# Kernel optimization log

Hardware: AMD Instinct MI355X
Metric: run time of the kernel (lower is better)

The kernel has to match this reference:

```python
"""Two-layer hybrid streaming encoder trunk: one inference step serving two request groups that share every weight.

Layer 0 (even): Mamba-2 SSD (grouped B/C heads, causal depthwise conv on x/B/C, SiLU-gated RMSNorm, chunked scan) in parallel with a short gated convolution mixer (y = B * conv3(C * h)). Both draw from ONE combined input projection, and their outputs are concatenated into ONE output projection.
Layer 1 (odd): Griffin/Hawk recurrent block (GeLU gate branch, width-4 causal conv, RG-LRU via associative scan).
Every layer: pre-RMSNorm mixer + residual, then pre-RMSNorm gated ConvFFN (causal depthwise width-3 conv before the activation) + residual. One final RMSNorm.

Inputs:
  x_prompt (BATCH, SEQ, D_MODEL)            first SEQ frames of BATCH new streams (zero history)
  x_sample (DEC_BATCH, DEC_SEQ, D_MODEL)    next DEC_SEQ frames of DEC_BATCH running streams
  state_ssd_conv (DEC_BATCH, SSD_CONV-1, SSD_CONV_DIM)   last rows of SSD conv input
  state_ssd      (DEC_BATCH, SSD_HEADS, SSD_HEAD_DIM, SSD_STATE)
  state_sconv    (DEC_BATCH, SC_CONV-1, SC_WIDTH)        last rows of short-conv input (C*h)
  state_lru_conv (DEC_BATCH, LRU_CONV-1, LRU_WIDTH)      last rows of RG-LRU conv input
  state_lru      (DEC_BATCH, LRU_WIDTH)
  state_ffn_conv (DEPTH, DEC_BATCH, FFN_CONV-1, D_FF)    last up-projected (gate-branch) rows per layer
  followed by the weights.
Output tuple:
  (y_prompt (BATCH,SEQ,D_MODEL), y_sample (DEC_BATCH,DEC_SEQ,D_MODEL),
   p_ssd_conv (BATCH,3,SSD_CONV_DIM), p_ssd (BATCH,H,P,N), p_sconv (BATCH,2,SC_WIDTH),
   p_lru_conv (BATCH,3,LRU_WIDTH), p_lru (BATCH,LRU_WIDTH), p_ffn_conv (DEPTH,BATCH,2,D_FF),
   s_ssd_conv, s_ssd, s_sconv, s_lru_conv, s_lru, s_ffn_conv  (same layouts, leading DEC_BATCH))
"""
import jax, jax.numpy as jnp
from jax import lax
import numpy as np

D_MODEL = 1024
BATCH = 16
SEQ = 4096
DEPTH = 2
DEC_BATCH = 8
DEC_SEQ = 64

CHUNK = 64
EPS = 1e-6
SSD_HEADS = 16
SSD_HEAD_DIM = 64
SSD_INNER = SSD_HEADS * SSD_HEAD_DIM
SSD_GROUPS = 2
SSD_STATE = 128
SSD_CONV = 4
SSD_CONV_DIM = SSD_INNER + 2 * SSD_GROUPS * SSD_STATE
SC_WIDTH = 1024
SC_CONV = 3
AB_PROJ = SSD_INNER + SSD_CONV_DIM + SSD_HEADS + 3 * SC_WIDTH
AB_OUT = SSD_INNER + SC_WIDTH
LRU_WIDTH = 1024
LRU_HEADS = 4
LRU_BW = LRU_WIDTH // LRU_HEADS
LRU_CONV = 4
LRU_C = 8.0
D_FF = 2816
FFN_CONV = 3


def rmsnorm(x, g):
    xf = x.astype(jnp.float32)
    y = xf * lax.rsqrt(jnp.mean(xf * xf, axis=-1, keepdims=True) + EPS)
    return (y * g.astype(jnp.float32)).astype(x.dtype)


def causal_dwconv(x, w, b, buf):
    """x (B,L,C), w (K,C), b (C,), buf (B,K-1,C) previous inputs -> (y (B,L,C), new buf)."""
    K = w.shape[0]
    L = x.shape[1]
    xp = jnp.concatenate([buf.astype(x.dtype), x], axis=1)
    y = b + sum(xp[:, k:k + L] * w[k] for k in range(K))
    return y, xp[:, L:]


def ssd_scan(x, dt, A, Bm, Cm, h0):
    """Chunked SSD, exact per-token recurrence h_t = exp(dt_t A) h_{t-1} + dt_t B_t x_t^T, y_t = C_t h_t.
    x (b,L,H,P), dt (b,L,H), A (H,), Bm/Cm (b,L,G,N), h0 (b,H,P,N); all float32."""
    b, L, H, P = x.shape
    G, N = Bm.shape[2], Bm.shape[3]
    K = H // G
    cl = CHUNK if L % CHUNK == 0 else L
    nc = L // cl
    X = (x * dt[..., None]).reshape(b, nc, cl, G, K, P)
    dA = (dt * A).reshape(b, nc, cl, G, K)
    Bc = Bm.reshape(b, nc, cl, G, N)
    Cc = Cm.reshape(b, nc, cl, G, N)
    At = jnp.moveaxis(jnp.cumsum(dA, axis=2), 2, -1)
    mask = jnp.tril(jnp.ones((cl, cl), dtype=bool))
    seg = At[..., :, None] - At[..., None, :]
    Lmat = jnp.where(mask, jnp.exp(jnp.where(mask, seg, 0.0)), 0.0)
    CB = jnp.einsum('bclgn,bcsgn->bcgls', Cc, Bc)
    y_diag = jnp.einsum('bcgls,bcgkls,bcsgkp->bclgkp', CB, Lmat, X)
    decay_states = jnp.exp(At[..., -1:] - At)
    states = jnp.einsum('bclgn,bcgkl,bclgkp->bcgkpn', Bc, decay_states, X)
    chunk_decay = jnp.exp(At[..., -1])

    def step(h, inp):
        dec, s = inp
        return dec[..., None, None] * h + s, h

    h_fin, h_enter = lax.scan(step, h0.reshape(b, G, K, P, N),
                              (jnp.moveaxis(chunk_decay, 1, 0), jnp.moveaxis(states, 1, 0)))
    h_enter = jnp.moveaxis(h_enter, 0, 1)
    y_off = jnp.einsum('bclgn,bcgkpn,bcgkl->bclgkp', Cc, h_enter, jnp.exp(At))
    y = (y_diag + y_off).reshape(b, L, H, P)
    return y, h_fin.reshape(b, H, P, N)


def mixer_ab(h, st_conv, st_ssd, st_sc, w_in, conv_w, conv_b, dt_bias, a_log, d_skip, gnorm,
             sc_conv_w, sc_conv_b, w_out):
    b, L, _ = h.shape
    dtype = h.dtype
    proj = h @ w_in
    s1 = SSD_INNER
    s2 = s1 + SSD_CONV_DIM
    s3 = s2 + SSD_HEADS
    s4 = s3 + SC_WIDTH
    s5 = s4 + SC_WIDTH
    z, xbc, dt_raw = proj[..., :s1], proj[..., s1:s2], proj[..., s2:s3]
    g_b, g_c, sh = proj[..., s3:s4], proj[..., s4:s5], proj[..., s5:]
    xbc, new_conv = causal_dwconv(xbc, conv_w, conv_b, st_conv)
    xbc = jax.nn.silu(xbc).astype(jnp.float32)
    gn = SSD_GROUPS * SSD_STATE
    xs = xbc[..., :SSD_INNER].reshape(b, L, SSD_HEADS, SSD_HEAD_DIM)
    Bm = xbc[..., SSD_INNER:SSD_INNER + gn].reshape(b, L, SSD_GROUPS, SSD_STATE)
    Cm = xbc[..., SSD_INNER + gn:].reshape(b, L, SSD_GROUPS, SSD_STATE)
    dt = jax.nn.softplus(dt_raw.astype(jnp.float32) + dt_bias.astype(jnp.float32))
    A = -jnp.exp(a_log.astype(jnp.float32))
    y, new_ssd = ssd_scan(xs, dt, A, Bm, Cm, st_ssd.astype(jnp.float32))
    y = (y + d_skip.astype(jnp.float32)[:, None] * xs).reshape(b, L, SSD_INNER)
    y = rmsnorm((y * jax.nn.silu(z.astype(jnp.float32))), gnorm).astype(dtype)
    u, new_sc = causal_dwconv(g_c * sh, sc_conv_w, sc_conv_b, st_sc)
    ysc = g_b * u
    out = jnp.concatenate([y, ysc], axis=-1) @ w_out
    return out, new_conv, new_ssd.astype(dtype), new_sc


def mixer_c(h, st_conv, st_lru, w_in, conv_w, conv_b, wa, ba, wx, bx, lam, w_out):
    b, L, _ = h.shape
    dtype = h.dtype
    proj = h @ w_in
    gate, xb = proj[..., :LRU_WIDTH], proj[..., LRU_WIDTH:]
    xb, new_conv = causal_dwconv(xb, conv_w, conv_b, st_conv)
    xh = xb.reshape(b, L, LRU_HEADS, LRU_BW)
    r = jax.nn.sigmoid(jnp.einsum('blhi,hij->blhj', xh, wa) + ba).reshape(b, L, LRU_WIDTH)
    i = jax.nn.sigmoid(jnp.einsum('blhi,hij->blhj', xh, wx) + bx).reshape(b, L, LRU_WIDTH)
    log_a = -LRU_C * r.astype(jnp.float32) * jax.nn.softplus(-lam.astype(jnp.float32))
    a = jnp.exp(log_a)
    mult = jnp.sqrt(-jnp.expm1(2.0 * log_a))
    u = mult * (i * xb).astype(jnp.float32)
    u = u.at[:, 0].add(a[:, 0] * st_lru.astype(jnp.float32))

    def comb(left, right):
        a1, b1 = left
        a2, b2 = right
        return a1 * a2, a2 * b1 + b2

    _, hs = lax.associative_scan(comb, (a, u), axis=1)
    out = (jax.nn.gelu(gate) * hs.astype(dtype)) @ w_out
    return out, new_conv, hs[:, -1].astype(dtype)


def conv_ffn(h, st, w_in, conv_w, conv_b, w_out):
    gu = h @ w_in
    g, u = gu[..., :D_FF], gu[..., D_FF:]
    g, new_st = causal_dwconv(g, conv_w, conv_b, st)
    return (jax.nn.gelu(g) * u) @ w_out, new_st


def setup_inputs(seed: int = 0) -> dict:
    key = jax.random.key(seed)
    it = iter(list(jax.random.split(key, 48)))
    f32 = jnp.float32

    def nrm(shape, s):
        return jax.random.normal(next(it), shape, f32) * s

    def uni(shape, lo, hi):
        return jax.random.uniform(next(it), shape, f32, lo, hi)

    dt0 = jnp.exp(uni((SSD_HEADS,), float(np.log(1e-3)), float(np.log(1e-1))))
    a0 = uni((LRU_WIDTH,), 0.9, 0.999)
    return {
        "x_prompt": nrm((BATCH, SEQ, D_MODEL), 1.0),
        "x_sample": nrm((DEC_BATCH, DEC_SEQ, D_MODEL), 1.0),
        "state_ssd_conv": nrm((DEC_BATCH, SSD_CONV - 1, SSD_CONV_DIM), 1.0),
        "state_ssd": nrm((DEC_BATCH, SSD_HEADS, SSD_HEAD_DIM, SSD_STATE), 0.1),
        "state_sconv": nrm((DEC_BATCH, SC_CONV - 1, SC_WIDTH), 1.0),
        "state_lru_conv": nrm((DEC_BATCH, LRU_CONV - 1, LRU_WIDTH), 1.0),
        "state_lru": nrm((DEC_BATCH, LRU_WIDTH), 0.5),
        "state_ffn_conv": nrm((DEPTH, DEC_BATCH, FFN_CONV - 1, D_FF), 1.0),
        "norm_mix": 1.0 + nrm((DEPTH, D_MODEL), 0.02),
        "norm_ffn": 1.0 + nrm((DEPTH, D_MODEL), 0.02),
        "norm_final": 1.0 + nrm((D_MODEL,), 0.02),
        "ab_w_in": nrm((D_MODEL, AB_PROJ), D_MODEL ** -0.5),
        "ssd_conv_w": nrm((SSD_CONV, SSD_CONV_DIM), SSD_CONV ** -0.5),
        "ssd_conv_b": nrm((SSD_CONV_DIM,), 0.02),
        "ssd_dt_bias": dt0 + jnp.log(-jnp.expm1(-dt0)),
        "ssd_a_log": jnp.log(uni((SSD_HEADS,), 1.0, 16.0)),
        "ssd_d": 1.0 + nrm((SSD_HEADS,), 0.1),
        "ssd_norm": 1.0 + nrm((SSD_INNER,), 0.02),
        "sc_conv_w": nrm((SC_CONV, SC_WIDTH), SC_CONV ** -0.5),
        "sc_conv_b": nrm((SC_WIDTH,), 0.02),
        "ab_w_out": nrm((AB_OUT, D_MODEL), AB_OUT ** -0.5),
        "lru_w_in": nrm((D_MODEL, 2 * LRU_WIDTH), D_MODEL ** -0.5),
        "lru_conv_w": nrm((LRU_CONV, LRU_WIDTH), LRU_CONV ** -0.5),
        "lru_conv_b": nrm((LRU_WIDTH,), 0.02),
        "lru_wa": nrm((LRU_HEADS, LRU_BW, LRU_BW), LRU_BW ** -0.5),
        "lru_ba": nrm((LRU_HEADS, LRU_BW), 0.02),
        "lru_wx": nrm((LRU_HEADS, LRU_BW, LRU_BW), LRU_BW ** -0.5),
        "lru_bx": nrm((LRU_HEADS, LRU_BW), 0.02),
        "lru_lambda": jnp.log(a0) - jnp.log1p(-a0),
        "lru_w_out": nrm((LRU_WIDTH, D_MODEL), LRU_WIDTH ** -0.5),
        "ffn_w_in": nrm((DEPTH, D_MODEL, 2 * D_FF), D_MODEL ** -0.5),
        "ffn_conv_w": nrm((DEPTH, FFN_CONV, D_FF), FFN_CONV ** -0.5),
        "ffn_conv_b": nrm((DEPTH, D_FF), 0.02),
        "ffn_w_out": nrm((DEPTH, D_FF, D_MODEL), D_FF ** -0.5),
    }


def reference(x_prompt, x_sample, state_ssd_conv, state_ssd, state_sconv, state_lru_conv, state_lru,
              state_ffn_conv, norm_mix, norm_ffn, norm_final, ab_w_in, ssd_conv_w, ssd_conv_b,
              ssd_dt_bias, ssd_a_log, ssd_d, ssd_norm, sc_conv_w, sc_conv_b, ab_w_out, lru_w_in,
              lru_conv_w, lru_conv_b, lru_wa, lru_ba, lru_wx, lru_bx, lru_lambda, lru_w_out,
              ffn_w_in, ffn_conv_w, ffn_conv_b, ffn_w_out):

    def run(x, s_ssd_conv, s_ssd, s_sc, s_lru_conv, s_lru, s_ffn):
        ffn_new = []
        for l in range(DEPTH):
            hn = rmsnorm(x, norm_mix[l])
            if l % 2 == 0:
                m, n_ssd_conv, n_ssd, n_sc = mixer_ab(
                    hn, s_ssd_conv, s_ssd, s_sc, ab_w_in, ssd_conv_w, ssd_conv_b, ssd_dt_bias,
                    ssd_a_log, ssd_d, ssd_norm, sc_conv_w, sc_conv_b, ab_w_out)
            else:
                m, n_lru_conv, n_lru = mixer_c(
                    hn, s_lru_conv, s_lru, lru_w_in, lru_conv_w, lru_conv_b, lru_wa, lru_ba,
                    lru_wx, lru_bx, lru_lambda, lru_w_out)
            x = x + m
            f, nf = conv_ffn(rmsnorm(x, norm_ffn[l]), s_ffn[l], ffn_w_in[l], ffn_conv_w[l],
                             ffn_conv_b[l], ffn_w_out[l])
            x = x + f
            ffn_new.append(nf)
        return (rmsnorm(x, norm_final), n_ssd_conv, n_ssd, n_sc, n_lru_conv, n_lru,
                jnp.stack(ffn_new, axis=0))

    bp = x_prompt.shape[0]
    dtp = x_prompt.dtype
    y_prompt, p_ssd_conv, p_ssd, p_sconv, p_lru_conv, p_lru, p_ffn_conv = run(
        x_prompt,
        jnp.zeros((bp, SSD_CONV - 1, SSD_CONV_DIM), dtp),
        jnp.zeros((bp, SSD_HEADS, SSD_HEAD_DIM, SSD_STATE), dtp),
        jnp.zeros((bp, SC_CONV - 1, SC_WIDTH), dtp),
        jnp.zeros((bp, LRU_CONV - 1, LRU_WIDTH), dtp),
        jnp.zeros((bp, LRU_WIDTH), dtp),
        jnp.zeros((DEPTH, bp, FFN_CONV - 1, D_FF), dtp))
    y_sample, s_ssd_conv, s_ssd, s_sconv, s_lru_conv, s_lru, s_ffn_conv = run(
        x_sample, state_ssd_conv, state_ssd, state_sconv, state_lru_conv, state_lru,
        state_ffn_conv)
    return (y_prompt, y_sample, p_ssd_conv, p_ssd, p_sconv, p_lru_conv, p_lru, p_ffn_conv,
            s_ssd_conv, s_ssd, s_sconv, s_lru_conv, s_lru, s_ffn_conv)
```

## Files before the change

### kernel.hip

```cpp
#include <hip/hip_runtime.h>
#include <hip/hip_cooperative_groups.h>
#include <cstdio>
namespace cg = cooperative_groups;

#define LAS __attribute__((address_space(3)))
typedef unsigned short bf16_t;
typedef short bf16x8 __attribute__((ext_vector_type(8)));
typedef float f32x4 __attribute__((ext_vector_type(4)));
typedef unsigned u32x4 __attribute__((ext_vector_type(4)));
typedef unsigned u32x2 __attribute__((ext_vector_type(2)));

constexpr int TP = 65536;
constexpr int TS = 512;
constexpr int T = TP + TS;
constexpr int DM = 1024;
constexpr int DFF = 2816;
constexpr int XBC = 1536;
constexpr int N1 = 5888;
constexpr float EPS = 1e-6f;
constexpr int NTHREADS = 512;
constexpr int LDS_BYTES = 131072 + 4096;

constexpr size_t O_Y = 0;
constexpr size_t O_P_SSDCONV = (size_t)T * DM;
constexpr size_t O_P_SSD = O_P_SSDCONV + 16 * 3 * XBC;
constexpr size_t O_P_SCONV = O_P_SSD + (size_t)16 * 16 * 64 * 128;
constexpr size_t O_P_LRUCONV = O_P_SCONV + 16 * 2 * 1024;
constexpr size_t O_P_LRU = O_P_LRUCONV + 16 * 3 * 1024;
constexpr size_t O_P_FFNCONV = O_P_LRU + 16 * 1024;
constexpr size_t O_S_SSDCONV = O_P_FFNCONV + 2 * 16 * 2 * DFF;
constexpr size_t O_S_SSD = O_S_SSDCONV + 8 * 3 * XBC;
constexpr size_t O_S_SCONV = O_S_SSD + (size_t)8 * 16 * 64 * 128;
constexpr size_t O_S_LRUCONV = O_S_SCONV + 8 * 2 * 1024;
constexpr size_t O_S_LRU = O_S_LRUCONV + 8 * 3 * 1024;
constexpr size_t O_S_FFNCONV = O_S_LRU + 8 * 1024;
constexpr size_t O_END = O_S_FFNCONV + 2 * 8 * 2 * DFF;

constexpr size_t al256(size_t x) { return (x + 255) & ~(size_t)255; }
constexpr size_t WS_W1 = 0;
constexpr size_t WS_W2 = WS_W1 + (size_t)N1 * 1024 * 2;
constexpr size_t WS_W3 = WS_W2 + (size_t)1024 * 2048 * 2;
constexpr size_t WS_W4 = WS_W3 + (size_t)2 * 5632 * 1024 * 2;
constexpr size_t WS_W5 = WS_W4 + (size_t)2 * 1024 * 2816 * 2;
constexpr size_t WS_W6 = WS_W5 + (size_t)2048 * 1024 * 2;
constexpr size_t WS_W7 = WS_W6 + (size_t)2048 * 256 * 2;
constexpr size_t WS_SP = WS_W7 + (size_t)1024 * 1024 * 2;
constexpr size_t WS_SSQ = WS_SP + 4096;
constexpr size_t WS_SL = al256(WS_SSQ + (size_t)T * 4);
constexpr size_t WS_HH = WS_SL + (size_t)1032 * 1024 * 4;
constexpr size_t WS_CIN = WS_HH + (size_t)1032 * 1024 * 4;
constexpr size_t WS_XN = al256(WS_CIN + (size_t)1032 * 1024 * 4);
constexpr size_t WS_ARENA = al256(WS_XN + (size_t)T * 1024 * 2);
constexpr size_t WS_A2 = WS_ARENA;
constexpr size_t WS_XBCP = WS_A2 + (size_t)T * 2048 * 2;
constexpr size_t WS_XBCA = WS_XBCP + (size_t)T * XBC * 2;
constexpr size_t WS_V = WS_XBCA + (size_t)T * XBC * 2;
constexpr size_t WS_DT = WS_V + (size_t)T * 1024 * 2;
constexpr size_t WS_END0 = WS_DT + (size_t)T * 16 * 4;
constexpr size_t WS_GP = WS_ARENA;
constexpr size_t WS_U = WS_GP + (size_t)T * DFF * 2;
constexpr size_t WS_END1 = WS_U + (size_t)T * DFF * 2;
constexpr size_t WS_GATE = WS_ARENA;
constexpr size_t WS_XBP = WS_GATE + (size_t)T * 1024 * 2;
constexpr size_t WS_XBC2 = WS_XBP + (size_t)T * 1024 * 2;
constexpr size_t WS_LA = WS_XBC2 + (size_t)T * 1024 * 2;
constexpr size_t WS_UU = WS_LA + (size_t)T * 1024 * 2;
constexpr size_t WS_END2 = WS_UU + (size_t)T * 1024 * 2;
constexpr size_t WS_NEED = WS_END0 > WS_END1 ? (WS_END0 > WS_END2 ? WS_END0 : WS_END2) : (WS_END1 > WS_END2 ? WS_END1 : WS_END2);

struct Params {
    const float* ptr[36];
};
__device__ __forceinline__ const float* IN(const Params& p, int i) { asm volatile("" : "+s"(i)); return p.ptr[i]; }
#define P_OUT(p) ((float*)IN(p, 34))
#define P_WS(p) ((unsigned char*)IN(p, 35))
enum { I_XP = 0, I_XS, I_ST_SSDCONV, I_ST_SSD, I_ST_SCONV, I_ST_LRUCONV, I_ST_LRU, I_ST_FFNCONV, I_NORM_MIX, I_NORM_FFN, I_NORM_FINAL,
       I_AB_WIN, I_SSD_CONVW, I_SSD_CONVB, I_DT_BIAS, I_A_LOG, I_SSD_D, I_SSD_NORM, I_SC_CONVW, I_SC_CONVB, I_AB_WOUT, I_LRU_WIN,
       I_LRU_CONVW, I_LRU_CONVB, I_LRU_WA, I_LRU_BA, I_LRU_WX, I_LRU_BX, I_LRU_LAMBDA, I_LRU_WOUT, I_FFN_WIN, I_FFN_CONVW, I_FFN_CONVB, I_FFN_WOUT };

struct Ctx { int bid, nblk, tid; };
__device__ __forceinline__ unsigned cvt_pk_bf16(float lo, float hi) { unsigned r; asm("v_cvt_pk_bf16_f32 %0, %1, %2" : "=v"(r) : "v"(lo), "v"(hi)); return r; }
__device__ __forceinline__ float bf_lo(unsigned w) { return __uint_as_float(w << 16); }
__device__ __forceinline__ float bf_hi(unsigned w) { return __uint_as_float(w & 0xffff0000u); }
__device__ __forceinline__ float sigmoidf_(float x) { return 1.0f / (1.0f + __expf(-x)); }
__device__ __forceinline__ float siluf_(float x) { return x / (1.0f + __expf(-x)); }
__device__ __forceinline__ float geluf_(float x) { const float u = 1.5957691216f * (x + 0.044715f * x * x * x); return x / (1.0f + __expf(-u)); }
__device__ __forceinline__ float softplusf_(float x) { return fmaxf(x, 0.0f) + log1pf(__expf(-fabsf(x))); }
__device__ __forceinline__ void unpack8(const u32x4 w, float (&f)[8]) {
    f[0] = bf_lo(w.x); f[1] = bf_hi(w.x); f[2] = bf_lo(w.y); f[3] = bf_hi(w.y); f[4] = bf_lo(w.z); f[5] = bf_hi(w.z); f[6] = bf_lo(w.w); f[7] = bf_hi(w.w);
}
__device__ __forceinline__ u32x4 pack8(const float (&f)[8]) {
    u32x4 w; w.x = cvt_pk_bf16(f[0], f[1]); w.y = cvt_pk_bf16(f[2], f[3]); w.z = cvt_pk_bf16(f[4], f[5]); w.w = cvt_pk_bf16(f[6], f[7]); return w;
}
__device__ __forceinline__ u32x4 pack44(const f32x4 a, const f32x4 b) {
    u32x4 w; w.x = cvt_pk_bf16(a[0], a[1]); w.y = cvt_pk_bf16(a[2], a[3]); w.z = cvt_pk_bf16(b[0], b[1]); w.w = cvt_pk_bf16(b[2], b[3]); return w;
}

constexpr int BM = 256, BK = 64, HALF = 128, HTB = HALF * BK * 2, NXCD = 8, WGM = 8;
__device__ __forceinline__ int lds_byte(int r, int c) { const int st = (r >> 4) * 2 + (c >> 5), rr = r & 15, cc = c & 31, ob = rr * 64 + cc * 2; return st * 1024 + (ob ^ (((ob >> 9) & 1) << 5)); }
__device__ __forceinline__ void stage_rc(int b, int& R, int& C) { const int st = b / 1024, sb = b % 1024, swz = sb ^ (((sb >> 9) & 1) << 5); R = (st >> 1) * 16 + swz / 64; C = (st & 1) * 32 + (swz % 64) / 2; }
__device__ __forceinline__ int perm32(int rho) { const int n = rho >> 4, i = rho & 15; return 8 * (i >> 2) + 4 * n + (i & 3); }

struct Unit { int pm, pn; };
struct Gemm { const bf16_t* A; const bf16_t* Bt; int M, N, K, lda, a_shift, a_koff; };

struct StaticOrder {
    int nM, nN, nwg, G, c;
    __device__ void init(int M, int N, int G_, int c_) { nM = M / BM; nN = N / BM; nwg = nM * nN; G = G_; c = c_; }
    __device__ bool next(int i, Unit& u) const {
        const long L = (long)i * G + c; if (L >= nwg) return false;
        int wgid = (int)L; { const int q = nwg / NXCD, r = nwg % NXCD, xcd = wgid % NXCD, off = wgid / NXCD; wgid = (xcd < r ? xcd * (q + 1) : r * (q + 1) + (xcd - r) * q) + off; }
        const int nig = WGM * nN, gid = wgid / nig, fm = gid * WGM, gsz = (nM - fm) < WGM ? (nM - fm) : WGM;
        u.pm = fm + ((wgid % nig) % gsz); u.pn = (wgid % nig) / gsz; return true;
    }
};

template <class Epi, bool MIDSCALE>
__device__ __forceinline__ void gemm_phase(const Ctx cx, LAS unsigned char* lds, const Gemm g, const Epi& E, const float* ssq) {
    const int tid = cx.tid, wid = __builtin_amdgcn_readfirstlane(tid >> 6), lane = tid & 63, wr = wid >> 2, wc = wid & 3, fr = lane & 15, fq = lane >> 4;
    int K_ = g.K; asm volatile("" : "+s"(K_));
    const int K = K_, nt = K / BK;
    StaticOrder S; S.init(g.M, g.N, cx.nblk, cx.bid);
    unsigned voffA[2], voffB[2];
#pragma unroll
    for (int i = 0; i < 2; ++i) { int R, C; stage_rc(tid * 16 + i * 8192, R, C); const int Rb = Epi::PERM ? ((R & ~31) + perm32(R & 31)) : R;
        voffA[i] = (unsigned)(R * g.lda + C) * 2u; voffB[i] = (unsigned)(Rb * K + C) * 2u; }
    const size_t kstep = (size_t)(BK * 2);
    const size_t hsA = (size_t)HALF * g.lda * 2, hsB = (size_t)HALF * K * 2;
    const size_t tsA = 2 * hsA, tsB = 2 * hsB;
    const unsigned ldsw = (unsigned)wid * 1024u;
    const int aoff = lds_byte(wr * 64 + fr, fq * 8), boff = lds_byte(wc * 32 + fr, fq * 8);
#define SA_(b, h) (((b) * 2 + (h)) * HTB)
#define SB_(b, h) ((4 + (b) * 2 + (h)) * HTB)
#define STAGE_(bufoff, gbase, voff) do { _Pragma("unroll") for (int _i = 0; _i < 2; ++_i) \
        __builtin_amdgcn_global_load_lds((const unsigned*)((const char*)(gbase) + (voff)[_i]), (LAS unsigned*)(lds + (bufoff) + ldsw + _i * 8192), 16, 0, 0); } while (0)
#define LDA_(dst, b, h) do { _Pragma("unroll") for (int m = 0; m < 4; ++m) _Pragma("unroll") for (int k = 0; k < 2; ++k) dst[m][k] = *(const LAS bf16x8*)(lds + SA_(b, h) + aoff + m * 2048 + k * 1024); } while (0)
#define LDB_(dst, b, h) do { _Pragma("unroll") for (int n = 0; n < 2; ++n) _Pragma("unroll") for (int k = 0; k < 2; ++k) dst[n][k] = *(const LAS bf16x8*)(lds + SB_(b, h) + boff + n * 2048 + k * 1024); } while (0)
#define MMA_(ai, bj, At, Bt) do { __builtin_amdgcn_s_setprio(1); _Pragma("unroll") for (int m = 0; m < 4; ++m) _Pragma("unroll") for (int n = 0; n < 2; ++n) _Pragma("unroll") for (int k = 0; k < 2; ++k) \
        acc[ai][bj][m][n] = __builtin_amdgcn_mfma_f32_16x16x32_bf16(Bt[n][k], At[m][k], acc[ai][bj][m][n], 0, 0, 0); __builtin_amdgcn_s_setprio(0); } while (0)
#define WAIT_V_(n) asm volatile("s_waitcnt vmcnt(" #n ")" ::: "memory")
#define WAIT_L_(n) asm volatile("s_waitcnt lgkmcnt(" #n ")" ::: "memory")
#define BAR_ __builtin_amdgcn_s_barrier()
#define SCHED_ __builtin_amdgcn_sched_barrier(0)
    Unit cur, nxt; int ui = 0;
    if (!S.next(0, cur)) return;
    f32x4 acc[2][2][4][2];
#pragma unroll
    for (int a = 0; a < 2; ++a)
#pragma unroll
        for (int b = 0; b < 2; ++b)
#pragma unroll
            for (int m = 0; m < 4; ++m)
#pragma unroll
                for (int n = 0; n < 2; ++n) acc[a][b][m][n] = (f32x4){0.f, 0.f, 0.f, 0.f};
    bf16x8 At[4][2], B0[2][2], B1[2][2];
    const char* cA = (const char*)g.A + (size_t)cur.pm * tsA + (size_t)((cur.pn >> g.a_shift) * g.a_koff) * 2;
    const char* cB = (const char*)g.Bt + (size_t)cur.pn * tsB;
    STAGE_(SB_(0, 0), cB, voffB); STAGE_(SA_(0, 0), cA, voffA); STAGE_(SB_(0, 1), cB + hsB, voffB); STAGE_(SA_(0, 1), cA + hsA, voffA);
    if (wr == 1) BAR_;
    WAIT_V_(4); BAR_;
    STAGE_(SB_(1, 0), cB + kstep, voffB); STAGE_(SA_(1, 0), cA + kstep, voffA); STAGE_(SB_(1, 1), cB + hsB + kstep, voffB);
    WAIT_V_(6); BAR_;
    for (;;) {
        const bool has_next = S.next(ui + 1, nxt);
        const char* nA = has_next ? (const char*)g.A + (size_t)nxt.pm * tsA + (size_t)((nxt.pn >> g.a_shift) * g.a_koff) * 2 : cA;
        const char* nB = has_next ? (const char*)g.Bt + (size_t)nxt.pn * tsB : cB;
        for (int t = 0; t < nt; t += 2) {
            const bool last = (t == nt - 2);
            const char* a1 = cA + (size_t)(t + 1) * kstep;
            const char* a2 = last ? nA : cA + (size_t)(t + 2) * kstep; const char* b2 = last ? nB : cB + (size_t)(t + 2) * kstep;
            const char* a3 = a2 + kstep; const char* b3 = b2 + kstep;
            if (MIDSCALE && t == 16) {
                int rb = cur.pm * BM + wr * 64 + fr; asm volatile("" : "+v"(rb));
#pragma unroll
                for (int ai = 0; ai < 2; ++ai)
#pragma unroll
                    for (int m = 0; m < 4; ++m) {
                        const float sc = rsqrtf(ssq[rb + ai * HALF + m * 16] * (1.0f / 1024.0f) + EPS);
#pragma unroll
                        for (int bj = 0; bj < 2; ++bj)
#pragma unroll
                            for (int n = 0; n < 2; ++n) acc[ai][bj][m][n] *= sc;
                    }
            }
            LDB_(B0, 0, 0); SCHED_; LDA_(At, 0, 0); STAGE_(SA_(1, 1), a1 + hsA, voffA);
            WAIT_L_(8); BAR_; WAIT_L_(0); MMA_(0, 0, At, B0); BAR_; SCHED_;
            LDB_(B1, 0, 1); STAGE_(SB_(0, 0), b2, voffB);
            BAR_; WAIT_L_(0); MMA_(0, 1, At, B1); BAR_;
            LDA_(At, 0, 1); STAGE_(SA_(0, 0), a2, voffA);
            BAR_; WAIT_L_(0); MMA_(1, 0, At, B0); BAR_; SCHED_;
            STAGE_(SB_(0, 1), b2 + hsB, voffB);
            WAIT_V_(6); BAR_; MMA_(1, 1, At, B1); BAR_;
            LDB_(B0, 1, 0); SCHED_; LDA_(At, 1, 0); STAGE_(SA_(0, 1), a2 + hsA, voffA);
            WAIT_L_(8); BAR_; WAIT_L_(0); MMA_(0, 0, At, B0); BAR_; SCHED_;
            LDB_(B1, 1, 1); STAGE_(SB_(1, 0), b3, voffB);
            BAR_; WAIT_L_(0); MMA_(0, 1, At, B1); BAR_;
            LDA_(At, 1, 1); STAGE_(SA_(1, 0), a3, voffA);
            BAR_; WAIT_L_(0); MMA_(1, 0, At, B0); BAR_; SCHED_;
            STAGE_(SB_(1, 1), b3 + hsB, voffB);
            WAIT_V_(6); BAR_; MMA_(1, 1, At, B1); BAR_;
        }
        E(acc, cur, wr, wc, fr, fq);
        if (!has_next) break;
#pragma unroll
        for (int a = 0; a < 2; ++a)
#pragma unroll
            for (int b = 0; b < 2; ++b)
#pragma unroll
                for (int m = 0; m < 4; ++m)
#pragma unroll
                    for (int n = 0; n < 2; ++n) acc[a][b][m][n] = (f32x4){0.f, 0.f, 0.f, 0.f};
        cur = nxt; cA = nA; cB = nB; ++ui;
    }
    WAIT_V_(0);
    if (wr == 0) BAR_;
    BAR_;
#undef SA_
#undef SB_
#undef STAGE_
#undef LDA_
#undef LDB_
#undef MMA_
}

struct EpiG1 {
    static constexpr bool PERM = true;
    bf16_t* A2; bf16_t* XBCP; bf16_t* V; float* DT; const float* dt_bias;
    __device__ __forceinline__ void operator()(const f32x4 (&acc)[2][2][4][2], const Unit& u, int wr, int wc, int fr, int fq) const {
        const int row0 = u.pm * BM + wr * 64 + fr, lc = wc * 32 + 8 * fq;
        if (u.pn < 14) {
            bf16_t* base; int ld, colt;
            if (u.pn < 4) { base = A2; ld = 2048; colt = u.pn * 256; }
            else if (u.pn < 10) { base = XBCP; ld = XBC; colt = (u.pn - 4) * 256; }
            else { base = A2; ld = 2048; colt = 1024 + (u.pn - 10) * 256; }
#pragma unroll
            for (int ai = 0; ai < 2; ++ai)
#pragma unroll
                for (int m = 0; m < 4; ++m) { bf16_t* rowp = base + (size_t)(row0 + ai * HALF + m * 16) * ld + colt + lc;
#pragma unroll
                    for (int bj = 0; bj < 2; ++bj) *(u32x4*)(rowp + bj * HALF) = pack44(acc[ai][bj][m][0], acc[ai][bj][m][1]); }
        } else if (u.pn < 22) {
            const int ch0 = (u.pn - 14) * 128 + lc;
#pragma unroll
            for (int ai = 0; ai < 2; ++ai)
#pragma unroll
                for (int m = 0; m < 4; ++m) { bf16_t* rowp = V + (size_t)(row0 + ai * HALF + m * 16) * 1024 + ch0;
                    *(u32x4*)rowp = pack44(acc[ai][0][m][0] * acc[ai][1][m][0], acc[ai][0][m][1] * acc[ai][1][m][1]); }
        } else {
            if (wc == 0 && fq < 2) {
                const f32x4 b0 = *(const f32x4*)(dt_bias + 8 * fq), b1 = *(const f32x4*)(dt_bias + 8 * fq + 4);
#pragma unroll
                for (int ai = 0; ai < 2; ++ai)
#pragma unroll
                    for (int m = 0; m < 4; ++m) { float* rowp = DT + (size_t)(row0 + ai * HALF + m * 16) * 16 + 8 * fq;
                        f32x4 v0 = acc[ai][0][m][0] + b0, v1 = acc[ai][0][m][1] + b1;
#pragma unroll
                        for (int j = 0; j < 4; ++j) { v0[j] = softplusf_(v0[j]); v1[j] = softplusf_(v1[j]); }
                        *(f32x4*)rowp = v0; *(f32x4*)(rowp + 4) = v1; }
            }
        }
    }
};
struct EpiRes {
    static constexpr bool PERM = false;
    const float* xp; const float* xs; float* out;
    __device__ __forceinline__ void operator()(const f32x4 (&acc)[2][2][4][2], const Unit& u, int wr, int wc, int fr, int fq) const {
        const int row0 = u.pm * BM + wr * 64 + fr, col0 = u.pn * BM + wc * 32 + 4 * fq;
#pragma unroll
        for (int ai = 0; ai < 2; ++ai)
#pragma unroll
            for (int m = 0; m < 4; ++m) { const int row = row0 + ai * HALF + m * 16;
                const float* src = row < TP ? xp + (size_t)row * DM : xs + (size_t)(row - TP) * DM;
                float* dstp = out + (size_t)row * DM + col0;
#pragma unroll
                for (int bj = 0; bj < 2; ++bj)
#pragma unroll
                    for (int n = 0; n < 2; ++n) *(f32x4*)(dstp + bj * HALF + n * 16) = *(const f32x4*)(src + col0 + bj * HALF + n * 16) + acc[ai][bj][m][n]; }
    }
};
struct EpiFfnIn {
    static constexpr bool PERM = true;
    bf16_t* GP; bf16_t* U;
    __device__ __forceinline__ void operator()(const f32x4 (&acc)[2][2][4][2], const Unit& u, int wr, int wc, int fr, int fq) const {
        const int row0 = u.pm * BM + wr * 64 + fr, ch0 = u.pn * 128 + wc * 32 + 8 * fq;
#pragma unroll
        for (int ai = 0; ai < 2; ++ai)
#pragma unroll
            for (int m = 0; m < 4; ++m) { const size_t o = (size_t)(row0 + ai * HALF + m * 16) * DFF + ch0;
                *(u32x4*)(GP + o) = pack44(acc[ai][0][m][0], acc[ai][0][m][1]); *(u32x4*)(U + o) = pack44(acc[ai][1][m][0], acc[ai][1][m][1]); }
    }
};
struct EpiLruIn {
    static constexpr bool PERM = true;
    bf16_t* GATE; bf16_t* XBP;
    __device__ __forceinline__ void operator()(const f32x4 (&acc)[2][2][4][2], const Unit& u, int wr, int wc, int fr, int fq) const {
        const int row0 = u.pm * BM + wr * 64 + fr, lc = wc * 32 + 8 * fq;
        const bool isgate = u.pn < 4;
        bf16_t* base = isgate ? GATE : XBP; const int colt = (isgate ? u.pn : u.pn - 4) * 256 + lc;
#pragma unroll
        for (int ai = 0; ai < 2; ++ai)
#pragma unroll
            for (int m = 0; m < 4; ++m) { bf16_t* rowp = base + (size_t)(row0 + ai * HALF + m * 16) * 1024 + colt;
#pragma unroll
                for (int bj = 0; bj < 2; ++bj) { f32x4 v0 = acc[ai][bj][m][0], v1 = acc[ai][bj][m][1];
                    if (isgate) {
#pragma unroll
                        for (int j = 0; j < 4; ++j) { v0[j] = geluf_(v0[j]); v1[j] = geluf_(v1[j]); } }
                    *(u32x4*)(rowp + bj * HALF) = pack44(v0, v1); } }
    }
};
struct EpiLruGate {
    static constexpr bool PERM = true;
    const bf16_t* XBC2; bf16_t* LA; bf16_t* UU; const float* ba; const float* bx; const float* sp;
    __device__ __forceinline__ void operator()(const f32x4 (&acc)[2][2][4][2], const Unit& u, int wr, int wc, int fr, int fq) const {
        const int row0 = u.pm * BM + wr * 64 + fr, ch0 = (u.pn >> 1) * 256 + (u.pn & 1) * 128 + wc * 32 + 8 * fq;
#pragma unroll
        for (int ai = 0; ai < 2; ++ai)
#pragma unroll
            for (int m = 0; m < 4; ++m) {
#pragma unroll
                for (int n = 0; n < 2; ++n) { const size_t o = (size_t)(row0 + ai * HALF + m * 16) * 1024 + ch0 + 4 * n;
                    const u32x2 xw = *(const u32x2*)(XBC2 + o);
                    const f32x4 vba = *(const f32x4*)(ba + ch0 + 4 * n), vbx = *(const f32x4*)(bx + ch0 + 4 * n), vsp = *(const f32x4*)(sp + ch0 + 4 * n);
                    const float xb[4] = {bf_lo(xw.x), bf_hi(xw.x), bf_lo(xw.y), bf_hi(xw.y)};
                    float la[4], uu[4];
#pragma unroll
                    for (int j = 0; j < 4; ++j) {
                        const float r = sigmoidf_(acc[ai][0][m][n][j] + vba[j]), ig = sigmoidf_(acc[ai][1][m][n][j] + vbx[j]);
                        const float l = -8.0f * r * vsp[j]; la[j] = l;
                        const float mult = sqrtf(fmaxf(0.0f, 1.0f - __expf(2.0f * l)));
                        uu[j] = mult * ig * xb[j]; }
                    u32x2 w1, w2; w1.x = cvt_pk_bf16(la[0], la[1]); w1.y = cvt_pk_bf16(la[2], la[3]); w2.x = cvt_pk_bf16(uu[0], uu[1]); w2.y = cvt_pk_bf16(uu[2], uu[3]);
                    *(u32x2*)(LA + o) = w1; *(u32x2*)(UU + o) = w2; }
                asm volatile("" ::: "memory"); }
    }
};

__device__ __forceinline__ void wconv_tile(const Ctx cx, const float* src, int ld_src, int nvalid, const float* gain, int k0, bf16_t* dst, int K, LAS unsigned char* lds) {
    const int tid = cx.tid; LAS bf16_t* L = (LAS bf16_t*)lds;
    { const int j = tid & 63, kk = tid >> 6;
#pragma unroll
      for (int i = 0; i < 8; ++i) { const int k = kk + 8 * i; float v = 0.f; if (j < nvalid) { v = src[(size_t)k * ld_src + j]; if (gain) v *= gain[k0 + k]; }
          L[j * 66 + k] = (bf16_t)(cvt_pk_bf16(v, 0.f) & 0xffffu); } }
    __syncthreads();
    { const int n = tid >> 3, kq = tid & 7; const LAS unsigned* q = (const LAS unsigned*)(L + n * 66 + kq * 8);
      u32x4 w; w.x = q[0]; w.y = q[1]; w.z = q[2]; w.w = q[3];
      *(u32x4*)(dst + (size_t)n * K + kq * 8) = w; }
    __syncthreads();
}
__device__ __forceinline__ void phase_prep(const Ctx cx, const Params& p, LAS unsigned char* lds) {
    unsigned char* ws = P_WS(p);
    constexpr int NT1 = 92 * 16, NT2 = 16 * 32, NT3 = 88 * 16, NT4 = 16 * 44, NT5 = 32 * 16, NT6 = 32 * 4, NT7 = 16 * 16;
    constexpr int NTASK = NT1 + NT2 + 2 * NT3 + 2 * NT4 + NT5 + NT6 + NT7;
    for (int task = cx.bid; task < NTASK; task += cx.nblk) {
        int id = task;
        if (id < NT1) { const int ntile = id / 16, kt = id % 16, n0 = ntile * 64, k0 = kt * 64, pn = n0 >> 8, lc0 = n0 & 255;
            int col, nv = 64;
            if (pn < 10) col = n0; else if (pn < 14) col = 2576 + (n0 - 2560);
            else if (pn < 22) col = (lc0 < 128 ? 3600 : 4624) + (pn - 14) * 128 + (lc0 & 127);
            else { col = 2560; nv = (lc0 == 0) ? 16 : 0; }
            wconv_tile(cx, IN(p, I_AB_WIN) + (size_t)k0 * 5648 + col, 5648, nv, IN(p, I_NORM_MIX), k0, (bf16_t*)(ws + WS_W1) + (size_t)n0 * 1024 + k0, 1024, lds); continue; }
        id -= NT1;
        if (id < NT2) { const int ntile = id / 32, kt = id % 32, n0 = ntile * 64, k0 = kt * 64;
            wconv_tile(cx, IN(p, I_AB_WOUT) + (size_t)k0 * 1024 + n0, 1024, 64, k0 < 1024 ? IN(p, I_SSD_NORM) : nullptr, k0, (bf16_t*)(ws + WS_W2) + (size_t)n0 * 2048 + k0, 2048, lds); continue; }
        id -= NT2;
        if (id < 2 * NT3) { const int l = id / NT3; id -= l * NT3; const int ntile = id / 16, kt = id % 16, n0 = ntile * 64, k0 = kt * 64, pn = n0 >> 8, lc0 = n0 & 255;
            const int col = (lc0 < 128 ? 0 : DFF) + pn * 128 + (lc0 & 127);
            wconv_tile(cx, IN(p, I_FFN_WIN) + (size_t)l * 1024 * 5632 + (size_t)k0 * 5632 + col, 5632, 64, IN(p, I_NORM_FFN) + l * 1024, k0, (bf16_t*)(ws + WS_W3) + (size_t)l * 5632 * 1024 + (size_t)n0 * 1024 + k0, 1024, lds); continue; }
        id -= 2 * NT3;
        if (id < 2 * NT4) { const int l = id / NT4; id -= l * NT4; const int ntile = id / 44, kt = id % 44, n0 = ntile * 64, k0 = kt * 64;
            wconv_tile(cx, IN(p, I_FFN_WOUT) + (size_t)l * DFF * 1024 + (size_t)k0 * 1024 + n0, 1024, 64, nullptr, k0, (bf16_t*)(ws + WS_W4) + (size_t)l * 1024 * DFF + (size_t)n0 * DFF + k0, DFF, lds); continue; }
        id -= 2 * NT4;
        if (id < NT5) { const int ntile = id / 16, kt = id % 16, n0 = ntile * 64, k0 = kt * 64;
            wconv_tile(cx, IN(p, I_LRU_WIN) + (size_t)k0 * 2048 + n0, 2048, 64, IN(p, I_NORM_MIX) + 1024, k0, (bf16_t*)(ws + WS_W5) + (size_t)n0 * 1024 + k0, 1024, lds); continue; }
        id -= NT5;
        if (id < NT6) { const int ntile = id / 4, kt = id % 4, n0 = ntile * 64, k0 = kt * 64, head = n0 >> 9, within = n0 & 511, pnl = within >> 8, lc0 = within & 255;
            const int ch = pnl * 128 + (lc0 & 127);
            const float* srcm = (lc0 < 128 ? IN(p, I_LRU_WA) : IN(p, I_LRU_WX)) + (size_t)head * 65536;
            wconv_tile(cx, srcm + (size_t)k0 * 256 + ch, 256, 64, nullptr, k0, (bf16_t*)(ws + WS_W6) + (size_t)n0 * 256 + k0, 256, lds); continue; }
        id -= NT6;
        { const int ntile = id / 16, kt = id % 16, n0 = ntile * 64, k0 = kt * 64;
            wconv_tile(cx, IN(p, I_LRU_WOUT) + (size_t)k0 * 1024 + n0, 1024, 64, nullptr, k0, (bf16_t*)(ws + WS_W7) + (size_t)n0 * 1024 + k0, 1024, lds); }
    }
    const int gt = cx.bid * NTHREADS + cx.tid, gs = cx.nblk * NTHREADS;
    for (int i = gt; i < 1024; i += gs) ((float*)(ws + WS_SP))[i] = softplusf_(-IN(p, I_LRU_LAMBDA)[i]);
    for (int i = gt; i < T; i += gs) ((float*)(ws + WS_SSQ))[i] = 0.f;
}

__device__ __forceinline__ void phase_norm(const Ctx cx, const float* xp, const float* xs, bf16_t* XN) {
    const int wid = cx.tid >> 6, lane = cx.tid & 63;
    for (int row = cx.bid * 8 + wid; row < T; row += cx.nblk * 8) {
        const float* src = row < TP ? xp + (size_t)row * DM : xs + (size_t)(row - TP) * DM;
        f32x4 v[4]; float s = 0.f;
#pragma unroll
        for (int j = 0; j < 4; ++j) { v[j] = *(const f32x4*)(src + lane * 4 + j * 256); s += v[j][0] * v[j][0] + v[j][1] * v[j][1] + v[j][2] * v[j][2] + v[j][3] * v[j][3]; }
#pragma unroll
        for (int o = 32; o >= 1; o >>= 1) s += __shfl_xor(s, o);
        const float rs = rsqrtf(s * (1.0f / 1024.0f) + EPS);
#pragma unroll
        for (int j = 0; j < 4; ++j) { u32x2 w; w.x = cvt_pk_bf16(v[j][0] * rs, v[j][1] * rs); w.y = cvt_pk_bf16(v[j][2] * rs, v[j][3] * rs);
            *(u32x2*)(XN + (size_t)row * DM + lane * 4 + j * 256) = w; }
    }
}
__device__ __forceinline__ void phase_final_norm(const Ctx cx, float* x, const float* gain) {
    const int wid = cx.tid >> 6, lane = cx.tid & 63;
    f32x4 gv[4];
#pragma unroll
    for (int j = 0; j < 4; ++j) gv[j] = *(const f32x4*)(gain + lane * 4 + j * 256);
    for (int row = cx.bid * 8 + wid; row < T; row += cx.nblk * 8) {
        float* src = x + (size_t)row * DM;
        f32x4 v[4]; float s = 0.f;
#pragma unroll
        for (int j = 0; j < 4; ++j) { v[j] = *(const f32x4*)(src + lane * 4 + j * 256); s += v[j][0] * v[j][0] + v[j][1] * v[j][1] + v[j][2] * v[j][2] + v[j][3] * v[j][3]; }
#pragma unroll
        for (int o = 32; o >= 1; o >>= 1) s += __shfl_xor(s, o);
        const float rs = rsqrtf(s * (1.0f / 1024.0f) + EPS);
#pragma unroll
        for (int j = 0; j < 4; ++j) *(f32x4*)(src + lane * 4 + j * 256) = v[j] * rs * gv[j];
    }
}

template <int KW, int MODE>
__device__ __forceinline__ void phase_conv(const Ctx cx, const bf16_t* src, int ld_src, int NC, const float* w, const float* bias, bf16_t* dst, int ld_dst,
                           const float* st_in, float* out_p, float* out_s) {
    const int ncg = NC >> 3, total = (T / 16) * ncg;
    for (int item = cx.bid * NTHREADS + cx.tid; item < total; item += cx.nblk * NTHREADS) {
        const int cgi = item % ncg, seg = item / ncg, c0 = cgi * 8, r0 = seg * 16;
        int seq, t0, L; if (r0 < TP) { seq = r0 >> 12; t0 = r0 & 4095; L = 4096; } else { seq = 16 + ((r0 - TP) >> 6); t0 = (r0 - TP) & 63; L = 64; }
        float wv[KW][8], bv[8];
#pragma unroll
        for (int k = 0; k < KW; ++k) { const f32x4 a = *(const f32x4*)(w + (size_t)k * NC + c0), b = *(const f32x4*)(w + (size_t)k * NC + c0 + 4);
#pragma unroll
            for (int j = 0; j < 4; ++j) { wv[k][j] = a[j]; wv[k][4 + j] = b[j]; } }
        { const f32x4 a = *(const f32x4*)(bias + c0), b = *(const f32x4*)(bias + c0 + 4);
#pragma unroll
          for (int j = 0; j < 4; ++j) { bv[j] = a[j]; bv[4 + j] = b[j]; } }
        float win[KW - 1][8];
#pragma unroll
        for (int k = 0; k < KW - 1; ++k) {
            if (t0 > 0) unpack8(*(const u32x4*)(src + (size_t)(r0 - (KW - 1) + k) * ld_src + c0), win[k]);
            else if (seq >= 16) { const float* sp_ = st_in + ((size_t)(seq - 16) * (KW - 1) + k) * NC + c0; const f32x4 a = *(const f32x4*)sp_, b = *(const f32x4*)(sp_ + 4);
#pragma unroll
                for (int j = 0; j < 4; ++j) { win[k][j] = a[j]; win[k][4 + j] = b[j]; } }
            else {
#pragma unroll
                for (int j = 0; j < 8; ++j) win[k][j] = 0.f; }
        }
#pragma unroll
        for (int h = 0; h < 2; ++h) {
            u32x4 rows[8], aux[8];
#pragma unroll
            for (int i = 0; i < 8; ++i) { rows[i] = *(const u32x4*)(src + (size_t)(r0 + h * 8 + i) * ld_src + c0);
                if (MODE == 1 || MODE == 2) aux[i] = *(const u32x4*)(dst + (size_t)(r0 + h * 8 + i) * ld_dst + c0); }
#pragma unroll
            for (int i = 0; i < 8; ++i) {
                float cur[8], y[8]; unpack8(rows[i], cur);
#pragma unroll
                for (int j = 0; j < 8; ++j) { float a = bv[j] + wv[KW - 1][j] * cur[j];
#pragma unroll
                    for (int k = 0; k < KW - 1; ++k) a += wv[k][j] * win[k][j];
                    y[j] = a; }
#pragma unroll
                for (int j = 0; j < 8; ++j) {
#pragma unroll
                    for (int k = 0; k < KW - 2; ++k) win[k][j] = win[k + 1][j];
                    win[KW - 2][j] = cur[j]; }
                if (MODE == 0) {
#pragma unroll
                    for (int j = 0; j < 8; ++j) y[j] = siluf_(y[j]); }
                if (MODE == 1) { float gq[8]; unpack8(aux[i], gq);
#pragma unroll
                    for (int j = 0; j < 8; ++j) y[j] = y[j] * gq[j]; }
                if (MODE == 2) { float uq[8]; unpack8(aux[i], uq);
#pragma unroll
                    for (int j = 0; j < 8; ++j) y[j] = geluf_(y[j]) * uq[j]; }
                *(u32x4*)(dst + (size_t)(r0 + h * 8 + i) * ld_dst + c0) = pack8(y);
            }
            if (h == 1 && t0 + 16 == L) {
                float* ob = (seq < 16 ? out_p + (size_t)seq * (KW - 1) * NC : out_s + (size_t)(seq - 16) * (KW - 1) * NC) + c0;
#pragma unroll
                for (int j = 0; j < KW - 1; ++j) { float f[8]; unpack8(rows[8 - (KW - 1) + j], f);
                    *(f32x4*)(ob + (size_t)j * NC) = (f32x4){f[0], f[1], f[2], f[3]}; *(f32x4*)(ob + (size_t)j * NC + 4) = (f32x4){f[4], f[5], f[6], f[7]}; }
            }
        }
    }
}

constexpr int SC_CS = 0, SC_BS = 17408, SC_BTS = 34816, SC_XTS = 53248, SC_XDS = 62464, SC_HS = 71680, SC_MS = 89088, SC_AS = 98304, SC_SQ = 98560;
__device__ __forceinline__ void ssd_task(const Ctx cx, const Params& p, LAS unsigned char* lds, int seq, int hd) {
    const int tid = cx.tid, wid = tid >> 6, lane = tid & 63, fr = lane & 15, fq = lane >> 4;
    unsigned char* ws = P_WS(p);
    const bf16_t* XBCA = (const bf16_t*)(ws + WS_XBCA); bf16_t* A2 = (bf16_t*)(ws + WS_A2); const float* DT = (const float*)(ws + WS_DT); float* SSQ = (float*)(ws + WS_SSQ);
    const int g = hd >> 3, nchunks = seq < 16 ? 64 : 1;
    const size_t row_base = seq < 16 ? (size_t)seq * 4096 : (size_t)TP + (size_t)(seq - 16) * 64;
    const float Aneg = -__expf(IN(p, I_A_LOG)[hd]), Dh = IN(p, I_SSD_D)[hd];
    LAS float* As = (LAS float*)(lds + SC_AS); LAS float* Sq = (LAS float*)(lds + SC_SQ);
    f32x4 hst[4];
#pragma unroll
    for (int pt = 0; pt < 4; ++pt) {
        if (seq >= 16) hst[pt] = *(const f32x4*)(IN(p, I_ST_SSD) + ((size_t)((seq - 16) * 16 + hd) * 64 + 16 * pt + fr) * 128 + 16 * wid + 4 * fq);
        else hst[pt] = (f32x4){0.f, 0.f, 0.f, 0.f};
    }
    const int lt = wid >> 1, ph = wid & 1;
    for (int c = 0; c < nchunks; ++c) {
        const size_t r0 = row_base + (size_t)c * 64;
        const float dt_l = DT[(r0 + lane) * 16 + hd];
        float a = dt_l * Aneg;
#pragma unroll
        for (int o = 1; o < 64; o <<= 1) { const float t = __shfl_up(a, o); if (lane >= o) a += t; }
        const float a63 = __shfl(a, 63);
        const float wl = dt_l * __expf(a63 - a);
        if (wid == 0) As[lane] = a;
#pragma unroll
        for (int i = 0; i < 2; ++i) { const int q = tid + i * 512, row = q >> 4, sg = q & 15;
            const bf16_t* gp = XBCA + (r0 + row) * XBC + 1024 + g * 128 + sg * 8;
            const u32x4 bv = *(const u32x4*)gp, cv = *(const u32x4*)(gp + 256);
            *(LAS u32x4*)(lds + SC_BS + row * 272 + sg * 16) = bv; *(LAS u32x4*)(lds + SC_CS + row * 272 + sg * 16) = cv; }
        { float f[8]; unpack8(*(const u32x4*)(XBCA + (r0 + lane) * XBC + hd * 64 + wid * 8), f);
          LAS bf16_t* xt = (LAS bf16_t*)(lds + SC_XTS), *xd = (LAS bf16_t*)(lds + SC_XDS);
#pragma unroll
          for (int j = 0; j < 8; ++j) { const unsigned w2 = cvt_pk_bf16(f[j] * dt_l, f[j] * wl); xt[(wid * 8 + j) * 72 + lane] = (bf16_t)(w2 & 0xffffu); xd[(wid * 8 + j) * 72 + lane] = (bf16_t)(w2 >> 16); } }
#pragma unroll
        for (int i = 0; i < 2; ++i) { const int sg = wid + 8 * i; const u32x4 bw = *(const u32x4*)(XBCA + (r0 + lane) * XBC + 1024 + g * 128 + sg * 8);
            LAS bf16_t* bt = (LAS bf16_t*)(lds + SC_BTS);
            bt[(sg * 8 + 0) * 72 + lane] = (bf16_t)(bw.x & 0xffffu); bt[(sg * 8 + 1) * 72 + lane] = (bf16_t)(bw.x >> 16);
            bt[(sg * 8 + 2) * 72 + lane] = (bf16_t)(bw.y & 0xffffu); bt[(sg * 8 + 3) * 72 + lane] = (bf16_t)(bw.y >> 16);
            bt[(sg * 8 + 4) * 72 + lane] = (bf16_t)(bw.z & 0xffffu); bt[(sg * 8 + 5) * 72 + lane] = (bf16_t)(bw.z >> 16);
            bt[(sg * 8 + 6) * 72 + lane] = (bf16_t)(bw.w & 0xffffu); bt[(sg * 8 + 7) * 72 + lane] = (bf16_t)(bw.w >> 16); }
#pragma unroll
        for (int pt = 0; pt < 4; ++pt) { u32x2 w2; w2.x = cvt_pk_bf16(hst[pt][0], hst[pt][1]); w2.y = cvt_pk_bf16(hst[pt][2], hst[pt][3]);
            *(LAS u32x2*)(lds + SC_HS + (16 * pt + fr) * 272 + (16 * wid + 4 * fq) * 2) = w2; }
        __syncthreads();
        f32x4 yacc[2];
        {
            bf16x8 cf[4];
#pragma unroll
            for (int kk = 0; kk < 4; ++kk) cf[kk] = *(const LAS bf16x8*)(lds + SC_CS + (16 * lt + fr) * 272 + kk * 64 + fq * 16);
            const float a_l = As[16 * lt + fr];
#pragma unroll
            for (int j = 0; j < 2; ++j) {
                const int st = 2 * ph + j;
                f32x4 cb = (f32x4){0.f, 0.f, 0.f, 0.f};
                if (st <= lt) {
#pragma unroll
                    for (int kk = 0; kk < 4; ++kk) { const bf16x8 bf = *(const LAS bf16x8*)(lds + SC_BS + (16 * st + fr) * 272 + kk * 64 + fq * 16);
                        cb = __builtin_amdgcn_mfma_f32_16x16x32_bf16(bf, cf[kk], cb, 0, 0, 0); }
                    const f32x4 as4 = *(const LAS f32x4*)(lds + SC_AS + (16 * st + 4 * fq) * 4);
#pragma unroll
                    for (int r = 0; r < 4; ++r) { const int s = 16 * st + 4 * fq + r, l = 16 * lt + fr; cb[r] = (s <= l) ? cb[r] * __expf(a_l - as4[r]) : 0.f; }
                }
                u32x2 w2; w2.x = cvt_pk_bf16(cb[0], cb[1]); w2.y = cvt_pk_bf16(cb[2], cb[3]);
                *(LAS u32x2*)(lds + SC_MS + (16 * lt + fr) * 144 + (16 * st + 4 * fq) * 2) = w2;
            }
            const float el = __expf(a_l);
#pragma unroll
            for (int j = 0; j < 2; ++j) { const int pt = 2 * ph + j; f32x4 y = (f32x4){0.f, 0.f, 0.f, 0.f};
#pragma unroll
                for (int kk = 0; kk < 4; ++kk) { const bf16x8 hf = *(const LAS bf16x8*)(lds + SC_HS + (16 * pt + fr) * 272 + kk * 64 + fq * 16);
                    y = __builtin_amdgcn_mfma_f32_16x16x32_bf16(hf, cf[kk], y, 0, 0, 0); }
                yacc[j] = y * el; }
        }
        {
            const float dec = __expf(a63);
            bf16x8 btf[2];
#pragma unroll
            for (int kk = 0; kk < 2; ++kk) btf[kk] = *(const LAS bf16x8*)(lds + SC_BTS + (16 * wid + fr) * 144 + kk * 64 + fq * 16);
#pragma unroll
            for (int pt = 0; pt < 4; ++pt) { f32x4 h = hst[pt] * dec;
#pragma unroll
                for (int kk = 0; kk < 2; ++kk) { const bf16x8 xf = *(const LAS bf16x8*)(lds + SC_XDS + (16 * pt + fr) * 144 + kk * 64 + fq * 16);
                    h = __builtin_amdgcn_mfma_f32_16x16x32_bf16(btf[kk], xf, h, 0, 0, 0); }
                hst[pt] = h; }
        }
        __syncthreads();
        {
            bf16x8 mf[2];
#pragma unroll
            for (int kk = 0; kk < 2; ++kk) mf[kk] = *(const LAS bf16x8*)(lds + SC_MS + (16 * lt + fr) * 144 + kk * 64 + fq * 16);
            float sq = 0.f;
            const size_t row = r0 + 16 * lt + fr;
#pragma unroll
            for (int j = 0; j < 2; ++j) { const int pt = 2 * ph + j; f32x4 y = yacc[j];
#pragma unroll
                for (int kk = 0; kk < 2; ++kk) { const bf16x8 xf = *(const LAS bf16x8*)(lds + SC_XTS + (16 * pt + fr) * 144 + kk * 64 + fq * 16);
                    y = __builtin_amdgcn_mfma_f32_16x16x32_bf16(xf, mf[kk], y, 0, 0, 0); }
                const int col = hd * 64 + 16 * pt + 4 * fq;
                const u32x2 zw = *(const u32x2*)(A2 + row * 2048 + col), xw = *(const u32x2*)(XBCA + row * XBC + col);
                const float z0 = bf_lo(zw.x), z1 = bf_hi(zw.x), z2 = bf_lo(zw.y), z3 = bf_hi(zw.y);
                const float x0 = bf_lo(xw.x), x1 = bf_hi(xw.x), x2 = bf_lo(xw.y), x3 = bf_hi(xw.y);
                const float g0 = (y[0] + Dh * x0) * siluf_(z0), g1 = (y[1] + Dh * x1) * siluf_(z1), g2 = (y[2] + Dh * x2) * siluf_(z2), g3 = (y[3] + Dh * x3) * siluf_(z3);
                sq += g0 * g0 + g1 * g1 + g2 * g2 + g3 * g3;
                u32x2 ow; ow.x = cvt_pk_bf16(g0, g1); ow.y = cvt_pk_bf16(g2, g3);
                *(u32x2*)(A2 + row * 2048 + col) = ow; }
            sq += __shfl_xor(sq, 16); sq += __shfl_xor(sq, 32);
            if (fq == 0) Sq[ph * 64 + 16 * lt + fr] = sq;
        }
        __syncthreads();
        if (tid < 64) atomicAdd(SSQ + r0 + tid, Sq[tid] + Sq[64 + tid]);
    }
    float* so = (seq < 16 ? P_OUT(p) + O_P_SSD + (size_t)(seq * 16 + hd) * 8192 : P_OUT(p) + O_S_SSD + (size_t)((seq - 16) * 16 + hd) * 8192);
#pragma unroll
    for (int pt = 0; pt < 4; ++pt) *(f32x4*)(so + (size_t)(16 * pt + fr) * 128 + 16 * wid + 4 * fq) = hst[pt];
    __syncthreads();
}
__device__ __forceinline__ void phase_ssd(const Ctx cx, const Params& p, LAS unsigned char* lds) {
    for (int task = cx.bid; task < 384; task += cx.nblk) {
        if (task < 256) ssd_task(cx, p, lds, task >> 4, task & 15);
        else ssd_task(cx, p, lds, 16 + ((task - 256) >> 4), (task - 256) & 15);
    }
}

__device__ __forceinline__ void phase_lru_a(const Ctx cx, const bf16_t* LA, const bf16_t* UU, float* SL, float* HH) {
    const int total = 1032 * 128;
    for (int item = cx.bid * NTHREADS + cx.tid; item < total; item += cx.nblk * NTHREADS) {
        const int cgi = item & 127, ch = item >> 7, c0 = cgi * 8; const size_t r0 = (size_t)ch * 64;
        float sl[8], h[8];
#pragma unroll
        for (int j = 0; j < 8; ++j) { sl[j] = 0.f; h[j] = 0.f; }
        for (int i0 = 0; i0 < 64; i0 += 8) {
            u32x4 la[8], uu[8];
#pragma unroll
            for (int i = 0; i < 8; ++i) { la[i] = *(const u32x4*)(LA + (r0 + i0 + i) * 1024 + c0); uu[i] = *(const u32x4*)(UU + (r0 + i0 + i) * 1024 + c0); }
#pragma unroll
            for (int i = 0; i < 8; ++i) { float l[8], u[8]; unpack8(la[i], l); unpack8(uu[i], u);
#pragma unroll
                for (int j = 0; j < 8; ++j) { sl[j] += l[j]; h[j] = __expf(l[j]) * h[j] + u[j]; } }
        }
        float* o1 = SL + (size_t)ch * 1024 + c0; float* o2 = HH + (size_t)ch * 1024 + c0;
        *(f32x4*)o1 = (f32x4){sl[0], sl[1], sl[2], sl[3]}; *(f32x4*)(o1 + 4) = (f32x4){sl[4], sl[5], sl[6], sl[7]};
        *(f32x4*)o2 = (f32x4){h[0], h[1], h[2], h[3]}; *(f32x4*)(o2 + 4) = (f32x4){h[4], h[5], h[6], h[7]};
    }
}
__device__ __forceinline__ void phase_lru_b(const Ctx cx, const Params& p, const float* SL, const float* HH, float* CIN) {
    for (int item = cx.bid * NTHREADS + cx.tid; item < 24 * 1024; item += cx.nblk * NTHREADS) {
        const int chn = item & 1023, seq = item >> 10;
        const int nch = seq < 16 ? 64 : 1, ch0 = seq < 16 ? seq * 64 : 1024 + (seq - 16);
        float c = seq < 16 ? 0.f : IN(p, I_ST_LRU)[(seq - 16) * 1024 + chn];
        for (int i0 = 0; i0 < nch; i0 += 16) {
            float sl[16], hh[16];
#pragma unroll
            for (int i = 0; i < 16; ++i) if (i0 + i < nch) { sl[i] = SL[(size_t)(ch0 + i0 + i) * 1024 + chn]; hh[i] = HH[(size_t)(ch0 + i0 + i) * 1024 + chn]; }
#pragma unroll
            for (int i = 0; i < 16; ++i) if (i0 + i < nch) { CIN[(size_t)(ch0 + i0 + i) * 1024 + chn] = c; c = __expf(sl[i]) * c + hh[i]; }
        }
        (seq < 16 ? P_OUT(p) + O_P_LRU + seq * 1024 : P_OUT(p) + O_S_LRU + (seq - 16) * 1024)[chn] = c;
    }
}
__device__ __forceinline__ void phase_lru_c(const Ctx cx, const bf16_t* LA, const bf16_t* UU, const float* CIN, bf16_t* GATE) {
    const int total = 1032 * 128;
    for (int item = cx.bid * NTHREADS + cx.tid; item < total; item += cx.nblk * NTHREADS) {
        const int cgi = item & 127, ch = item >> 7, c0 = cgi * 8; const size_t r0 = (size_t)ch * 64;
        float h[8];
        { const float* ci = CIN + (size_t)ch * 1024 + c0; const f32x4 a = *(const f32x4*)ci, b = *(const f32x4*)(ci + 4);
#pragma unroll
          for (int j = 0; j < 4; ++j) { h[j] = a[j]; h[4 + j] = b[j]; } }
        for (int i0 = 0; i0 < 64; i0 += 8) {
            u32x4 la[8], uu[8], gt[8];
#pragma unroll
            for (int i = 0; i < 8; ++i) { la[i] = *(const u32x4*)(LA + (r0 + i0 + i) * 1024 + c0); uu[i] = *(const u32x4*)(UU + (r0 + i0 + i) * 1024 + c0); gt[i] = *(const u32x4*)(GATE + (r0 + i0 + i) * 1024 + c0); }
#pragma unroll
            for (int i = 0; i < 8; ++i) { float l[8], u[8], gq[8], o[8]; unpack8(la[i], l); unpack8(uu[i], u); unpack8(gt[i], gq);
#pragma unroll
                for (int j = 0; j < 8; ++j) { h[j] = __expf(l[j]) * h[j] + u[j]; o[j] = gq[j] * h[j]; }
                *(u32x4*)(GATE + (r0 + i0 + i) * 1024 + c0) = pack8(o); }
        }
    }
}

constexpr int NPHASE = 22;
__device__ __forceinline__ void run_phase(const Params& p, int ph, LAS unsigned char* lds) {
    Ctx cx; { int b = blockIdx.x, n = gridDim.x, t = threadIdx.x; asm volatile("" : "+s"(b), "+s"(n), "+v"(t)); cx.bid = b; cx.nblk = n; cx.tid = t; }
    unsigned char* ws = P_WS(p);
    bf16_t* XN = (bf16_t*)(ws + WS_XN);
    float* Y = P_OUT(p) + O_Y;
    switch (ph) {
    case 0: phase_prep(cx, p, lds); phase_norm(cx, IN(p, I_XP), IN(p, I_XS), XN); break;
    case 1: { Gemm g{XN, (const bf16_t*)(ws + WS_W1), T, N1, 1024, 1024, 0, 0};
        EpiG1 e{(bf16_t*)(ws + WS_A2), (bf16_t*)(ws + WS_XBCP), (bf16_t*)(ws + WS_V), (float*)(ws + WS_DT), IN(p, I_DT_BIAS)};
        gemm_phase<EpiG1, false>(cx, lds, g, e, nullptr); } break;
    case 2:
        phase_conv<4, 0>(cx, (const bf16_t*)(ws + WS_XBCP), XBC, XBC, IN(p, I_SSD_CONVW), IN(p, I_SSD_CONVB), (bf16_t*)(ws + WS_XBCA), XBC, IN(p, I_ST_SSDCONV), P_OUT(p) + O_P_SSDCONV, P_OUT(p) + O_S_SSDCONV);
        phase_conv<3, 1>(cx, (const bf16_t*)(ws + WS_V), 1024, 1024, IN(p, I_SC_CONVW), IN(p, I_SC_CONVB), (bf16_t*)(ws + WS_A2) + 1024, 2048, IN(p, I_ST_SCONV), P_OUT(p) + O_P_SCONV, P_OUT(p) + O_S_SCONV);
        break;
    case 3: phase_ssd(cx, p, lds); break;
    case 4: { Gemm g{(const bf16_t*)(ws + WS_A2), (const bf16_t*)(ws + WS_W2), T, 1024, 2048, 2048, 0, 0};
        EpiRes e{IN(p, I_XP), IN(p, I_XS), Y};
        gemm_phase<EpiRes, true>(cx, lds, g, e, (const float*)(ws + WS_SSQ)); } break;
    case 5: phase_norm(cx, Y, Y + (size_t)TP * DM, XN); break;
    case 6: { Gemm g{XN, (const bf16_t*)(ws + WS_W3), T, 5632, 1024, 1024, 0, 0};
        EpiFfnIn e{(bf16_t*)(ws + WS_GP), (bf16_t*)(ws + WS_U)};
        gemm_phase<EpiFfnIn, false>(cx, lds, g, e, nullptr); } break;
    case 7: phase_conv<3, 2>(cx, (const bf16_t*)(ws + WS_GP), DFF, DFF, IN(p, I_FFN_CONVW), IN(p, I_FFN_CONVB), (bf16_t*)(ws + WS_U), DFF, IN(p, I_ST_FFNCONV), P_OUT(p) + O_P_FFNCONV, P_OUT(p) + O_S_FFNCONV); break;
    case 8: { Gemm g{(const bf16_t*)(ws + WS_U), (const bf16_t*)(ws + WS_W4), T, 1024, DFF, DFF, 0, 0};
        EpiRes e{Y, Y + (size_t)TP * DM, Y};
        gemm_phase<EpiRes, false>(cx, lds, g, e, nullptr); } break;
    case 9: phase_norm(cx, Y, Y + (size_t)TP * DM, XN); break;
    case 10: { Gemm g{XN, (const bf16_t*)(ws + WS_W5), T, 2048, 1024, 1024, 0, 0};
        EpiLruIn e{(bf16_t*)(ws + WS_GATE), (bf16_t*)(ws + WS_XBP)};
        gemm_phase<EpiLruIn, false>(cx, lds, g, e, nullptr); } break;
    case 11: phase_conv<4, 3>(cx, (const bf16_t*)(ws + WS_XBP), 1024, 1024, IN(p, I_LRU_CONVW), IN(p, I_LRU_CONVB), (bf16_t*)(ws + WS_XBC2), 1024, IN(p, I_ST_LRUCONV), P_OUT(p) + O_P_LRUCONV, P_OUT(p) + O_S_LRUCONV); break;
    case 12: { Gemm g{(const bf16_t*)(ws + WS_XBC2), (const bf16_t*)(ws + WS_W6), T, 2048, 256, 1024, 1, 256};
        EpiLruGate e{(const bf16_t*)(ws + WS_XBC2), (bf16_t*)(ws + WS_LA), (bf16_t*)(ws + WS_UU), IN(p, I_LRU_BA), IN(p, I_LRU_BX), (const float*)(ws + WS_SP)};
        gemm_phase<EpiLruGate, false>(cx, lds, g, e, nullptr); } break;
    case 13: phase_lru_a(cx, (const bf16_t*)(ws + WS_LA), (const bf16_t*)(ws + WS_UU), (float*)(ws + WS_SL), (float*)(ws + WS_HH)); break;
    case 14: phase_lru_b(cx, p, (const float*)(ws + WS_SL), (const float*)(ws + WS_HH), (float*)(ws + WS_CIN)); break;
    case 15: phase_lru_c(cx, (const bf16_t*)(ws + WS_LA), (const bf16_t*)(ws + WS_UU), (const float*)(ws + WS_CIN), (bf16_t*)(ws + WS_GATE)); break;
    case 16: { Gemm g{(const bf16_t*)(ws + WS_GATE), (const bf16_t*)(ws + WS_W7), T, 1024, 1024, 1024, 0, 0};
        EpiRes e{Y, Y + (size_t)TP * DM, Y};
        gemm_phase<EpiRes, false>(cx, lds, g, e, nullptr); } break;
    case 17: phase_norm(cx, Y, Y + (size_t)TP * DM, XN); break;
    case 18: { Gemm g{XN, (const bf16_t*)(ws + WS_W3) + (size_t)5632 * 1024, T, 5632, 1024, 1024, 0, 0};
        EpiFfnIn e{(bf16_t*)(ws + WS_GP), (bf16_t*)(ws + WS_U)};
        gemm_phase<EpiFfnIn, false>(cx, lds, g, e, nullptr); } break;
    case 19: phase_conv<3, 2>(cx, (const bf16_t*)(ws + WS_GP), DFF, DFF, IN(p, I_FFN_CONVW) + 3 * DFF, IN(p, I_FFN_CONVB) + DFF, (bf16_t*)(ws + WS_U), DFF, IN(p, I_ST_FFNCONV) + 8 * 2 * DFF, P_OUT(p) + O_P_FFNCONV + 16 * 2 * DFF, P_OUT(p) + O_S_FFNCONV + 8 * 2 * DFF); break;
    case 20: { Gemm g{(const bf16_t*)(ws + WS_U), (const bf16_t*)(ws + WS_W4) + (size_t)1024 * DFF, T, 1024, DFF, DFF, 0, 0};
        EpiRes e{Y, Y + (size_t)TP * DM, Y};
        gemm_phase<EpiRes, false>(cx, lds, g, e, nullptr); } break;
    case 21: phase_final_norm(cx, Y, IN(p, I_NORM_FINAL)); break;
    default: break;
    }
}

__global__ void __launch_bounds__(NTHREADS, 2) fwd_mega(Params p, int ph_lo, int ph_hi) {
    extern __shared__ __attribute__((aligned(16))) unsigned char smem[];
    LAS unsigned char* lds = (LAS unsigned char*)smem;
    cg::grid_group grid = cg::this_grid();
    for (int ph = ph_lo; ph < ph_hi; ++ph) {
        run_phase(p, ph, lds);
        if (ph + 1 < ph_hi) grid.sync();
    }
}

#ifndef MK_MULTI
#define MK_MULTI 0
#endif

extern "C" void kernel_launch(void* const* d_in, const int* in_sizes, int n_in, void* d_out, int out_size, void* d_ws, size_t ws_size, hipStream_t stream) {
    static int grid = 0;
    if (grid == 0) {
        if (n_in != 34 || (size_t)out_size != O_END || ws_size < WS_NEED) { fprintf(stderr, "kernel_launch: unexpected shapes (n_in %d out %d ws %zu need %zu)\n", n_in, out_size, ws_size, (size_t)WS_NEED); grid = -1; return; }
        int dev = 0, cus = 0, per_cu = 0;
        hipGetDevice(&dev); hipDeviceGetAttribute(&cus, hipDeviceAttributeMultiprocessorCount, dev);
        if (hipFuncSetAttribute((const void*)fwd_mega, hipFuncAttributeMaxDynamicSharedMemorySize, LDS_BYTES) != hipSuccess) { fprintf(stderr, "kernel_launch: hipFuncSetAttribute failed\n"); grid = -1; return; }
        if (hipOccupancyMaxActiveBlocksPerMultiprocessor(&per_cu, (const void*)fwd_mega, NTHREADS, LDS_BYTES) != hipSuccess || per_cu < 1) { fprintf(stderr, "kernel_launch: occupancy query says %d\n", per_cu); per_cu = 1; }
        (void)hipGetLastError();
        grid = cus;
    }
    if (grid < 0) return;
    Params p{};
    for (int i = 0; i < 34; ++i) p.ptr[i] = (const float*)d_in[i];
    p.ptr[34] = (const float*)d_out; p.ptr[35] = (const float*)d_ws;
#if MK_MULTI
    for (int ph = 0; ph < NPHASE; ++ph) { int lo = ph, hi = ph + 1; void* args[] = {&p, &lo, &hi};
        hipError_t e = hipLaunchCooperativeKernel((const void*)fwd_mega, dim3(grid), dim3(NTHREADS), args, LDS_BYTES, stream);
        if (e != hipSuccess) { fprintf(stderr, "launch failed: %s\n", hipGetErrorString(e)); break; } }
#else
    int lo = 0, hi = NPHASE; void* args[] = {&p, &lo, &hi};
    hipError_t e = hipLaunchCooperativeKernel((const void*)fwd_mega, dim3(grid), dim3(NTHREADS), args, LDS_BYTES, stream);
    if (e != hipSuccess) fprintf(stderr, "cooperative launch failed: %s (grid %d)\n", hipGetErrorString(e), grid);
#endif
}
```

Baseline: 6.777 ms.

## Fuse RMSNorm into residual epilogues, fuse FFN conv into up-proj, add XCD barrier

Residual GEMM epilogues now write the bf16 normalized-input buffer and accumulate per-row sum of squares atomically, so the separate norm phases disappear and normalization is applied as a row scale in the consumer GEMM epilogues. The FFN causal conv and GeLU gating are fused into the up-projection epilogue using DPP lane rotations, with a small fix-up phase for tile-boundary rows and the state outputs. The SSD scan prefetches the next chunk's operands into registers. Grid syncs after the first phase are replaced with a custom XCD-aware barrier. The residual stream is now held in bf16 rather than fp32, which loses precision, and the atomics and the custom barrier add correctness risk.

```diff
diff --git a/kernel.hip b/kernel.hip
--- a/kernel.hip
+++ b/kernel.hip
@@ -45,8 +45,9 @@
 constexpr size_t WS_W6 = WS_W5 + (size_t)2048 * 1024 * 2;
 constexpr size_t WS_W7 = WS_W6 + (size_t)2048 * 256 * 2;
 constexpr size_t WS_SP = WS_W7 + (size_t)1024 * 1024 * 2;
-constexpr size_t WS_SSQ = WS_SP + 4096;
-constexpr size_t WS_SL = al256(WS_SSQ + (size_t)T * 4);
+constexpr size_t WS_BAR = WS_SP + 4096;
+constexpr size_t WS_SSQ = WS_BAR + 16384;
+constexpr size_t WS_SL = al256(WS_SSQ + (size_t)5 * T * 4);
 constexpr size_t WS_HH = WS_SL + (size_t)1032 * 1024 * 4;
 constexpr size_t WS_CIN = WS_HH + (size_t)1032 * 1024 * 4;
 constexpr size_t WS_XN = al256(WS_CIN + (size_t)1032 * 1024 * 4);
@@ -57,9 +58,11 @@
 constexpr size_t WS_V = WS_XBCA + (size_t)T * XBC * 2;
 constexpr size_t WS_DT = WS_V + (size_t)T * 1024 * 2;
 constexpr size_t WS_END0 = WS_DT + (size_t)T * 16 * 4;
-constexpr size_t WS_GP = WS_ARENA;
-constexpr size_t WS_U = WS_GP + (size_t)T * DFF * 2;
-constexpr size_t WS_END1 = WS_U + (size_t)T * DFF * 2;
+constexpr size_t WS_H = WS_ARENA;
+constexpr size_t WS_GH = WS_H + (size_t)T * DFF * 2;
+constexpr size_t WS_GT = WS_GH + (size_t)1032 * 2 * DFF * 2;
+constexpr size_t WS_UH = WS_GT + (size_t)1032 * 2 * DFF * 2;
+constexpr size_t WS_END1 = WS_UH + (size_t)1032 * 2 * DFF * 2;
 constexpr size_t WS_GATE = WS_ARENA;
 constexpr size_t WS_XBP = WS_GATE + (size_t)T * 1024 * 2;
 constexpr size_t WS_XBC2 = WS_XBP + (size_t)T * 1024 * 2;
@@ -261,38 +264,71 @@
         }
     }
 };
-struct EpiRes {
-    static constexpr bool PERM = false;
-    const float* xp; const float* xs; float* out;
+template <bool SRC_F32> struct EpiRes {
+    static constexpr bool PERM = true;
+    const float* xp; const float* xs; bf16_t* XN; float* ssq;
     __device__ __forceinline__ void operator()(const f32x4 (&acc)[2][2][4][2], const Unit& u, int wr, int wc, int fr, int fq) const {
-        const int row0 = u.pm * BM + wr * 64 + fr, col0 = u.pn * BM + wc * 32 + 4 * fq;
+        const int row0 = u.pm * BM + wr * 64 + fr, col0 = u.pn * BM + wc * 32 + 8 * fq;
 #pragma unroll
         for (int ai = 0; ai < 2; ++ai)
 #pragma unroll
             for (int m = 0; m < 4; ++m) { const int row = row0 + ai * HALF + m * 16;
-                const float* src = row < TP ? xp + (size_t)row * DM : xs + (size_t)(row - TP) * DM;
-                float* dstp = out + (size_t)row * DM + col0;
-#pragma unroll
-                for (int bj = 0; bj < 2; ++bj)
-#pragma unroll
-                    for (int n = 0; n < 2; ++n) *(f32x4*)(dstp + bj * HALF + n * 16) = *(const f32x4*)(src + col0 + bj * HALF + n * 16) + acc[ai][bj][m][n]; }
+                bf16_t* xnp = XN + (size_t)row * DM + col0;
+                float sq = 0.f;
+#pragma unroll
+                for (int bj = 0; bj < 2; ++bj) {
+                    f32x4 v0, v1;
+                    if (SRC_F32) { const float* src = (row < TP ? xp + (size_t)row * DM : xs + (size_t)(row - TP) * DM) + col0 + bj * HALF; v0 = *(const f32x4*)src; v1 = *(const f32x4*)(src + 4); }
+                    else { const u32x4 w = *(const u32x4*)(xnp + bj * HALF); v0 = (f32x4){bf_lo(w.x), bf_hi(w.x), bf_lo(w.y), bf_hi(w.y)}; v1 = (f32x4){bf_lo(w.z), bf_hi(w.z), bf_lo(w.w), bf_hi(w.w)}; }
+                    v0 += acc[ai][bj][m][0]; v1 += acc[ai][bj][m][1];
+                    *(u32x4*)(xnp + bj * HALF) = pack44(v0, v1);
+                    sq += v0[0] * v0[0] + v0[1] * v0[1] + v0[2] * v0[2] + v0[3] * v0[3] + v1[0] * v1[0] + v1[1] * v1[1] + v1[2] * v1[2] + v1[3] * v1[3]; }
+                sq += __shfl_xor(sq, 16); sq += __shfl_xor(sq, 32);
+                if (fq == 0) atomicAdd(ssq + row, sq); }
     }
 };
-struct EpiFfnIn {
+__device__ __forceinline__ float dpp_ror1(float v) { return __int_as_float(__builtin_amdgcn_update_dpp(0, __float_as_int(v), 0x121, 0xf, 0xf, false)); }
+__device__ __forceinline__ float dpp_ror2(float v) { return __int_as_float(__builtin_amdgcn_update_dpp(0, __float_as_int(v), 0x122, 0xf, 0xf, false)); }
+struct EpiFfnFused {
     static constexpr bool PERM = true;
-    bf16_t* GP; bf16_t* U;
+    bf16_t* H; bf16_t* GH; bf16_t* GT; bf16_t* UH; const float* ssq; const float* cw; const float* cb;
     __device__ __forceinline__ void operator()(const f32x4 (&acc)[2][2][4][2], const Unit& u, int wr, int wc, int fr, int fq) const {
-        const int row0 = u.pm * BM + wr * 64 + fr, ch0 = u.pn * 128 + wc * 32 + 8 * fq;
-#pragma unroll
-        for (int ai = 0; ai < 2; ++ai)
-#pragma unroll
-            for (int m = 0; m < 4; ++m) { const size_t o = (size_t)(row0 + ai * HALF + m * 16) * DFF + ch0;
-                *(u32x4*)(GP + o) = pack44(acc[ai][0][m][0], acc[ai][0][m][1]); *(u32x4*)(U + o) = pack44(acc[ai][1][m][0], acc[ai][1][m][1]); }
+        const int ch0 = u.pn * 128 + wc * 32 + 8 * fq;
+        float w0[8], w1[8], w2[8], bb[8];
+#pragma unroll
+        for (int h = 0; h < 2; ++h) { const f32x4 a = *(const f32x4*)(cw + ch0 + 4 * h), b = *(const f32x4*)(cw + DFF + ch0 + 4 * h), c = *(const f32x4*)(cw + 2 * DFF + ch0 + 4 * h), d = *(const f32x4*)(cb + ch0 + 4 * h);
+#pragma unroll
+            for (int j = 0; j < 4; ++j) { w0[4 * h + j] = a[j]; w1[4 * h + j] = b[j]; w2[4 * h + j] = c[j]; bb[4 * h + j] = d[j]; } }
+#pragma unroll
+        for (int ai = 0; ai < 2; ++ai) {
+            const int grp = 4 * u.pm + 2 * ai + wr;
+            float p1[8], p2[8];
+#pragma unroll
+            for (int q = 0; q < 8; ++q) { p1[q] = 0.f; p2[q] = 0.f; }
+#pragma unroll
+            for (int m = 0; m < 4; ++m) {
+                const int row = u.pm * BM + ai * HALF + wr * 64 + m * 16 + fr;
+                const float sc = rsqrtf(ssq[row] * (1.0f / 1024.0f) + EPS);
+                float g[8], uu[8], c1[8], c2[8], hh[8];
+#pragma unroll
+                for (int n = 0; n < 2; ++n)
+#pragma unroll
+                    for (int j = 0; j < 4; ++j) { g[4 * n + j] = acc[ai][0][m][n][j] * sc; uu[4 * n + j] = acc[ai][1][m][n][j] * sc; }
+#pragma unroll
+                for (int q = 0; q < 8; ++q) { c1[q] = dpp_ror1(g[q]); c2[q] = dpp_ror2(g[q]); }
+                if (m == 0 && fr < 2) { const size_t o = ((size_t)grp * 2 + fr) * DFF + ch0; *(u32x4*)(GH + o) = pack8(g); *(u32x4*)(UH + o) = pack8(uu); }
+                if (m == 3 && fr >= 14) { const size_t o = ((size_t)grp * 2 + (fr - 14)) * DFF + ch0; *(u32x4*)(GT + o) = pack8(g); }
+#pragma unroll
+                for (int q = 0; q < 8; ++q) { const float gm1 = (fr == 0) ? p1[q] : c1[q], gm2 = (fr < 2) ? p2[q] : c2[q];
+                    hh[q] = geluf_(bb[q] + w0[q] * gm2 + w1[q] * gm1 + w2[q] * g[q]) * uu[q]; p1[q] = c1[q]; p2[q] = c2[q]; }
+                *(u32x4*)(H + (size_t)row * DFF + ch0) = pack8(hh);
+            }
+        }
     }
 };
 struct EpiLruIn {
     static constexpr bool PERM = true;
-    bf16_t* GATE; bf16_t* XBP;
+    bf16_t* GATE; bf16_t* XBP; const float* ssq;
     __device__ __forceinline__ void operator()(const f32x4 (&acc)[2][2][4][2], const Unit& u, int wr, int wc, int fr, int fq) const {
         const int row0 = u.pm * BM + wr * 64 + fr, lc = wc * 32 + 8 * fq;
         const bool isgate = u.pn < 4;
@@ -301,8 +337,9 @@
         for (int ai = 0; ai < 2; ++ai)
 #pragma unroll
             for (int m = 0; m < 4; ++m) { bf16_t* rowp = base + (size_t)(row0 + ai * HALF + m * 16) * 1024 + colt;
-#pragma unroll
-                for (int bj = 0; bj < 2; ++bj) { f32x4 v0 = acc[ai][bj][m][0], v1 = acc[ai][bj][m][1];
+                const float sc = rsqrtf(ssq[row0 + ai * HALF + m * 16] * (1.0f / 1024.0f) + EPS);
+#pragma unroll
+                for (int bj = 0; bj < 2; ++bj) { f32x4 v0 = acc[ai][bj][m][0] * sc, v1 = acc[ai][bj][m][1] * sc;
                     if (isgate) {
 #pragma unroll
                         for (int j = 0; j < 4; ++j) { v0[j] = geluf_(v0[j]); v1[j] = geluf_(v1[j]); } }
@@ -384,7 +421,7 @@
     }
     const int gt = cx.bid * NTHREADS + cx.tid, gs = cx.nblk * NTHREADS;
     for (int i = gt; i < 1024; i += gs) ((float*)(ws + WS_SP))[i] = softplusf_(-IN(p, I_LRU_LAMBDA)[i]);
-    for (int i = gt; i < T; i += gs) ((float*)(ws + WS_SSQ))[i] = 0.f;
+    for (int i = gt; i < 5 * T; i += gs) ((float*)(ws + WS_SSQ))[i] = 0.f;
 }
 
 __device__ __forceinline__ void phase_norm(const Ctx cx, const float* xp, const float* xs, bf16_t* XN) {
@@ -402,21 +439,24 @@
             *(u32x2*)(XN + (size_t)row * DM + lane * 4 + j * 256) = w; }
     }
 }
-__device__ __forceinline__ void phase_final_norm(const Ctx cx, float* x, const float* gain) {
+__device__ __forceinline__ void phase_final_norm(const Ctx cx, const bf16_t* XN, const float* ssq, const float* gain, float* y) {
     const int wid = cx.tid >> 6, lane = cx.tid & 63;
     f32x4 gv[4];
 #pragma unroll
-    for (int j = 0; j < 4; ++j) gv[j] = *(const f32x4*)(gain + lane * 4 + j * 256);
-    for (int row = cx.bid * 8 + wid; row < T; row += cx.nblk * 8) {
-        float* src = x + (size_t)row * DM;
-        f32x4 v[4]; float s = 0.f;
-#pragma unroll
-        for (int j = 0; j < 4; ++j) { v[j] = *(const f32x4*)(src + lane * 4 + j * 256); s += v[j][0] * v[j][0] + v[j][1] * v[j][1] + v[j][2] * v[j][2] + v[j][3] * v[j][3]; }
-#pragma unroll
-        for (int o = 32; o >= 1; o >>= 1) s += __shfl_xor(s, o);
-        const float rs = rsqrtf(s * (1.0f / 1024.0f) + EPS);
-#pragma unroll
-        for (int j = 0; j < 4; ++j) *(f32x4*)(src + lane * 4 + j * 256) = v[j] * rs * gv[j];
+    for (int j = 0; j < 4; ++j) gv[j] = *(const f32x4*)(gain + lane * 16 + j * 4);
+    for (int row0 = cx.bid * 8 + wid; row0 < T; row0 += cx.nblk * 32) {
+        u32x4 w[4][2]; float rs[4];
+#pragma unroll
+        for (int i = 0; i < 4; ++i) { const int row = row0 + i * cx.nblk * 8;
+            if (row < T) { w[i][0] = *(const u32x4*)(XN + (size_t)row * DM + lane * 16); w[i][1] = *(const u32x4*)(XN + (size_t)row * DM + lane * 16 + 8); rs[i] = rsqrtf(ssq[row] * (1.0f / 1024.0f) + EPS); } }
+#pragma unroll
+        for (int i = 0; i < 4; ++i) { const int row = row0 + i * cx.nblk * 8;
+            if (row < T) { float f[16]; { float a[8], b[8]; unpack8(w[i][0], a); unpack8(w[i][1], b);
+#pragma unroll
+                    for (int q = 0; q < 8; ++q) { f[q] = a[q]; f[8 + q] = b[q]; } }
+                float* dst = y + (size_t)row * DM + lane * 16;
+#pragma unroll
+                for (int j = 0; j < 4; ++j) *(f32x4*)(dst + j * 4) = (f32x4){f[4 * j], f[4 * j + 1], f[4 * j + 2], f[4 * j + 3]} * rs[i] * gv[j]; } }
     }
 }
 
@@ -482,6 +522,43 @@
                 for (int j = 0; j < KW - 1; ++j) { float f[8]; unpack8(rows[8 - (KW - 1) + j], f);
                     *(f32x4*)(ob + (size_t)j * NC) = (f32x4){f[0], f[1], f[2], f[3]}; *(f32x4*)(ob + (size_t)j * NC + 4) = (f32x4){f[4], f[5], f[6], f[7]}; }
             }
+        }
+    }
+}
+
+__device__ __forceinline__ void phase_ffn_fix(const Ctx cx, const bf16_t* GH, const bf16_t* GT, const bf16_t* UH, bf16_t* H, const float* cw, const float* cb,
+                                              const float* st_in, float* out_p, float* out_s) {
+    const int ncg = DFF / 8, total = 1032 * ncg;
+    for (int item = cx.bid * NTHREADS + cx.tid; item < total; item += cx.nblk * NTHREADS) {
+        const int cgi = item % ncg, G = item / ncg, c0 = cgi * 8;
+        int seq; bool first, lastg;
+        if (G < 1024) { seq = G >> 6; first = (G & 63) == 0; lastg = (G & 63) == 63; } else { seq = 16 + (G - 1024); first = true; lastg = true; }
+        float w0[8], w1[8], w2[8], bb[8], gm2[8], gm1[8], g0[8], g1[8], u0[8], u1[8];
+#pragma unroll
+        for (int h = 0; h < 2; ++h) { const f32x4 a = *(const f32x4*)(cw + c0 + 4 * h), b = *(const f32x4*)(cw + DFF + c0 + 4 * h), c = *(const f32x4*)(cw + 2 * DFF + c0 + 4 * h), d = *(const f32x4*)(cb + c0 + 4 * h);
+#pragma unroll
+            for (int j = 0; j < 4; ++j) { w0[4 * h + j] = a[j]; w1[4 * h + j] = b[j]; w2[4 * h + j] = c[j]; bb[4 * h + j] = d[j]; } }
+        if (!first) { unpack8(*(const u32x4*)(GT + ((size_t)(G - 1) * 2 + 0) * DFF + c0), gm2); unpack8(*(const u32x4*)(GT + ((size_t)(G - 1) * 2 + 1) * DFF + c0), gm1); }
+        else if (seq >= 16) { const float* s0 = st_in + ((size_t)(seq - 16) * 2) * DFF + c0;
+#pragma unroll
+            for (int h = 0; h < 2; ++h) { const f32x4 a = *(const f32x4*)(s0 + 4 * h), b = *(const f32x4*)(s0 + DFF + 4 * h);
+#pragma unroll
+                for (int j = 0; j < 4; ++j) { gm2[4 * h + j] = a[j]; gm1[4 * h + j] = b[j]; } } }
+        else {
+#pragma unroll
+            for (int q = 0; q < 8; ++q) { gm2[q] = 0.f; gm1[q] = 0.f; } }
+        unpack8(*(const u32x4*)(GH + ((size_t)G * 2 + 0) * DFF + c0), g0); unpack8(*(const u32x4*)(GH + ((size_t)G * 2 + 1) * DFF + c0), g1);
+        unpack8(*(const u32x4*)(UH + ((size_t)G * 2 + 0) * DFF + c0), u0); unpack8(*(const u32x4*)(UH + ((size_t)G * 2 + 1) * DFF + c0), u1);
+        float h0[8], h1[8];
+#pragma unroll
+        for (int q = 0; q < 8; ++q) { h0[q] = geluf_(bb[q] + w0[q] * gm2[q] + w1[q] * gm1[q] + w2[q] * g0[q]) * u0[q];
+            h1[q] = geluf_(bb[q] + w0[q] * gm1[q] + w1[q] * g0[q] + w2[q] * g1[q]) * u1[q]; }
+        *(u32x4*)(H + (size_t)(G * 64) * DFF + c0) = pack8(h0); *(u32x4*)(H + (size_t)(G * 64 + 1) * DFF + c0) = pack8(h1);
+        if (lastg) {
+            float* ob = (seq < 16 ? out_p + (size_t)seq * 2 * DFF : out_s + (size_t)(seq - 16) * 2 * DFF) + c0;
+#pragma unroll
+            for (int j = 0; j < 2; ++j) { float f[8]; unpack8(*(const u32x4*)(GT + ((size_t)G * 2 + j) * DFF + c0), f);
+                *(f32x4*)(ob + (size_t)j * DFF) = (f32x4){f[0], f[1], f[2], f[3]}; *(f32x4*)(ob + (size_t)j * DFF + 4) = (f32x4){f[4], f[5], f[6], f[7]}; }
         }
     }
 }
@@ -502,9 +579,17 @@
         else hst[pt] = (f32x4){0.f, 0.f, 0.f, 0.f};
     }
     const int lt = wid >> 1, ph = wid & 1;
+    float pf_dt; u32x4 pf_b[2], pf_c[2], pf_x, pf_bt[2];
+#define SSD_PREFETCH(cc) do { const size_t r0p = row_base + (size_t)(cc) * 64; \
+        pf_dt = DT[(r0p + lane) * 16 + hd]; \
+        _Pragma("unroll") for (int i = 0; i < 2; ++i) { const int q = tid + i * 512, row = q >> 4, sg = q & 15; \
+            const bf16_t* gp = XBCA + (r0p + row) * XBC + 1024 + g * 128 + sg * 8; pf_b[i] = *(const u32x4*)gp; pf_c[i] = *(const u32x4*)(gp + 256); } \
+        pf_x = *(const u32x4*)(XBCA + (r0p + lane) * XBC + hd * 64 + wid * 8); \
+        _Pragma("unroll") for (int i = 0; i < 2; ++i) pf_bt[i] = *(const u32x4*)(XBCA + (r0p + lane) * XBC + 1024 + g * 128 + (wid + 8 * i) * 8); } while (0)
+    SSD_PREFETCH(0);
     for (int c = 0; c < nchunks; ++c) {
         const size_t r0 = row_base + (size_t)c * 64;
-        const float dt_l = DT[(r0 + lane) * 16 + hd];
+        const float dt_l = pf_dt;
         float a = dt_l * Aneg;
 #pragma unroll
         for (int o = 1; o < 64; o <<= 1) { const float t = __shfl_up(a, o); if (lane >= o) a += t; }
@@ -513,15 +598,13 @@
         if (wid == 0) As[lane] = a;
 #pragma unroll
         for (int i = 0; i < 2; ++i) { const int q = tid + i * 512, row = q >> 4, sg = q & 15;
-            const bf16_t* gp = XBCA + (r0 + row) * XBC + 1024 + g * 128 + sg * 8;
-            const u32x4 bv = *(const u32x4*)gp, cv = *(const u32x4*)(gp + 256);
-            *(LAS u32x4*)(lds + SC_BS + row * 272 + sg * 16) = bv; *(LAS u32x4*)(lds + SC_CS + row * 272 + sg * 16) = cv; }
-        { float f[8]; unpack8(*(const u32x4*)(XBCA + (r0 + lane) * XBC + hd * 64 + wid * 8), f);
+            *(LAS u32x4*)(lds + SC_BS + row * 272 + sg * 16) = pf_b[i]; *(LAS u32x4*)(lds + SC_CS + row * 272 + sg * 16) = pf_c[i]; }
+        { float f[8]; unpack8(pf_x, f);
           LAS bf16_t* xt = (LAS bf16_t*)(lds + SC_XTS), *xd = (LAS bf16_t*)(lds + SC_XDS);
 #pragma unroll
           for (int j = 0; j < 8; ++j) { const unsigned w2 = cvt_pk_bf16(f[j] * dt_l, f[j] * wl); xt[(wid * 8 + j) * 72 + lane] = (bf16_t)(w2 & 0xffffu); xd[(wid * 8 + j) * 72 + lane] = (bf16_t)(w2 >> 16); } }
 #pragma unroll
-        for (int i = 0; i < 2; ++i) { const int sg = wid + 8 * i; const u32x4 bw = *(const u32x4*)(XBCA + (r0 + lane) * XBC + 1024 + g * 128 + sg * 8);
+        for (int i = 0; i < 2; ++i) { const int sg = wid + 8 * i; const u32x4 bw = pf_bt[i];
             LAS bf16_t* bt = (LAS bf16_t*)(lds + SC_BTS);
             bt[(sg * 8 + 0) * 72 + lane] = (bf16_t)(bw.x & 0xffffu); bt[(sg * 8 + 1) * 72 + lane] = (bf16_t)(bw.x >> 16);
             bt[(sg * 8 + 2) * 72 + lane] = (bf16_t)(bw.y & 0xffffu); bt[(sg * 8 + 3) * 72 + lane] = (bf16_t)(bw.y >> 16);
@@ -530,6 +613,11 @@
 #pragma unroll
         for (int pt = 0; pt < 4; ++pt) { u32x2 w2; w2.x = cvt_pk_bf16(hst[pt][0], hst[pt][1]); w2.y = cvt_pk_bf16(hst[pt][2], hst[pt][3]);
             *(LAS u32x2*)(lds + SC_HS + (16 * pt + fr) * 272 + (16 * wid + 4 * fq) * 2) = w2; }
+        u32x2 ep_z[2], ep_x[2];
+#pragma unroll
+        for (int j = 0; j < 2; ++j) { const size_t rowe = r0 + 16 * lt + fr; const int col = hd * 64 + 16 * (2 * ph + j) + 4 * fq;
+            ep_z[j] = *(const u32x2*)(A2 + rowe * 2048 + col); ep_x[j] = *(const u32x2*)(XBCA + rowe * XBC + col); }
+        if (c + 1 < nchunks) SSD_PREFETCH(c + 1);
         __syncthreads();
         f32x4 yacc[2];
         {
@@ -585,7 +673,7 @@
                 for (int kk = 0; kk < 2; ++kk) { const bf16x8 xf = *(const LAS bf16x8*)(lds + SC_XTS + (16 * pt + fr) * 144 + kk * 64 + fq * 16);
                     y = __builtin_amdgcn_mfma_f32_16x16x32_bf16(xf, mf[kk], y, 0, 0, 0); }
                 const int col = hd * 64 + 16 * pt + 4 * fq;
-                const u32x2 zw = *(const u32x2*)(A2 + row * 2048 + col), xw = *(const u32x2*)(XBCA + row * XBC + col);
+                const u32x2 zw = ep_z[j], xw = ep_x[j];
                 const float z0 = bf_lo(zw.x), z1 = bf_hi(zw.x), z2 = bf_lo(zw.y), z3 = bf_hi(zw.y);
                 const float x0 = bf_lo(xw.x), x1 = bf_hi(xw.x), x2 = bf_lo(xw.y), x3 = bf_hi(xw.y);
                 const float g0 = (y[0] + Dh * x0) * siluf_(z0), g1 = (y[1] + Dh * x1) * siluf_(z1), g2 = (y[2] + Dh * x2) * siluf_(z2), g3 = (y[3] + Dh * x3) * siluf_(z3);
@@ -667,12 +755,74 @@
     }
 }
 
-constexpr int NPHASE = 22;
+#define XB_TMO      128
+#define XB_XCNT(j)  (256  + 64 * (j))
+#define XB_XSUB(j)  (1280 + 64 * (j))
+#define XB_XGEN(j)  (2304 + 64 * (j))
+#define XB_TOP      3328
+#define XB_TOPGEN   3392
+#define XCD_BAR_WORDS 3456
+#define XB_SPIN_CAP (1u << 18)
+__device__ __forceinline__ unsigned xb_ld(unsigned* p)              { return __hip_atomic_load(p, __ATOMIC_RELAXED, __HIP_MEMORY_SCOPE_AGENT); }
+__device__ __forceinline__ unsigned xb_add(unsigned* p, unsigned v) { return __hip_atomic_fetch_add(p, v, __ATOMIC_RELAXED, __HIP_MEMORY_SCOPE_AGENT); }
+__device__ __forceinline__ unsigned xb_xcc_id() { return (unsigned)__builtin_amdgcn_s_getreg((3 << 11) | 20) & 0xFu; }
+#define XB_SPIN(cond, bar) do { unsigned _sp = 0; while (cond) { __builtin_amdgcn_s_sleep(1); \
+    if ((++_sp & 255u) == 0u) { if (xb_ld(&(bar)[XB_TMO])) break; if (_sp > XB_SPIN_CAP) { atomicAdd(&(bar)[XB_TMO], 1u); break; } } } } while (0)
+struct XcdBarrier { unsigned* bar; unsigned x; volatile LAS unsigned* st; };
+__device__ __forceinline__ XcdBarrier xcd_barrier_post(unsigned* bar, volatile LAS unsigned* st) {
+    XcdBarrier b; b.bar = bar; b.x = xb_xcc_id(); b.st = st;
+    if (threadIdx.x == 0) (void)xb_add(&bar[XB_XCNT(b.x)], 1u);
+    return b;
+}
+__device__ __forceinline__ void xcd_barrier_complete(unsigned* bar, unsigned x, unsigned& nloc, unsigned& nx) {
+    const unsigned G = gridDim.x * gridDim.y * gridDim.z;
+    unsigned sum, cnt, mine, sp = 0u;
+    for (;;) {
+        sum = 0u; cnt = 0u; mine = 0u;
+#pragma unroll
+        for (unsigned j = 0; j < 16; ++j) { const unsigned c = xb_ld(&bar[XB_XCNT(j)]); sum += c; cnt += (c > 0u) ? 1u : 0u; mine = (j == x) ? c : mine; }
+        if (sum == G) break;
+        __builtin_amdgcn_s_sleep(1);
+        if ((++sp & 255u) == 0u) { if (xb_ld(&bar[XB_TMO])) break; if (sp > XB_SPIN_CAP) { atomicAdd(&bar[XB_TMO], 1u); break; } }
+    }
+    nloc = mine > 0u ? mine : 1u; nx = cnt > 0u ? cnt : 1u;
+}
+__device__ __forceinline__ void xcd_barrier(const XcdBarrier& b) {
+    asm volatile("s_waitcnt vmcnt(0)" ::: "memory");
+    __syncthreads();
+    if (threadIdx.x == 0) {
+        unsigned* bar = b.bar;
+        __builtin_amdgcn_s_waitcnt(0);
+        unsigned nloc = b.st[0], nx = b.st[1];
+        if (nloc == 0u) { xcd_barrier_complete(bar, b.x, nloc, nx); b.st[0] = nloc; b.st[1] = nx; }
+        const unsigned old = xb_add(&bar[XB_XSUB(b.x)], 1u);
+        const unsigned gen = old / nloc;
+        if (old + 1u == (gen + 1u) * nloc) {
+            __builtin_amdgcn_fence(__ATOMIC_RELEASE, "agent");
+            asm volatile("s_waitcnt vmcnt(0)" ::: "memory");
+            const unsigned og = xb_add(&bar[XB_TOP], 1u);
+            const unsigned tg = og / nx;
+            if (og + 1u == (tg + 1u) * nx) xb_add(&bar[XB_TOPGEN], 1u);
+            else XB_SPIN(xb_ld(&bar[XB_TOPGEN]) == tg, bar);
+            __builtin_amdgcn_fence(__ATOMIC_ACQUIRE, "agent");
+            xb_add(&bar[XB_XGEN(b.x)], 1u);
+            asm volatile("s_waitcnt vmcnt(0)" ::: "memory");
+        } else {
+            XB_SPIN(xb_ld(&bar[XB_XGEN(b.x)]) == gen, bar);
+            __builtin_amdgcn_fence(__ATOMIC_ACQUIRE, "agent");
+            asm volatile("s_waitcnt vmcnt(0)" ::: "memory");
+        }
+    }
+    __syncthreads();
+}
+
+constexpr int NPHASE = 19;
 __device__ __forceinline__ void run_phase(const Params& p, int ph, LAS unsigned char* lds) {
     Ctx cx; { int b = blockIdx.x, n = gridDim.x, t = threadIdx.x; asm volatile("" : "+s"(b), "+s"(n), "+v"(t)); cx.bid = b; cx.nblk = n; cx.tid = t; }
     unsigned char* ws = P_WS(p);
     bf16_t* XN = (bf16_t*)(ws + WS_XN);
     float* Y = P_OUT(p) + O_Y;
+    float* SSQ = (float*)(ws + WS_SSQ);
     switch (ph) {
     case 0: phase_prep(cx, p, lds); phase_norm(cx, IN(p, I_XP), IN(p, I_XS), XN); break;
     case 1: { Gemm g{XN, (const bf16_t*)(ws + WS_W1), T, N1, 1024, 1024, 0, 0};
@@ -684,39 +834,33 @@
         break;
     case 3: phase_ssd(cx, p, lds); break;
     case 4: { Gemm g{(const bf16_t*)(ws + WS_A2), (const bf16_t*)(ws + WS_W2), T, 1024, 2048, 2048, 0, 0};
-        EpiRes e{IN(p, I_XP), IN(p, I_XS), Y};
-        gemm_phase<EpiRes, true>(cx, lds, g, e, (const float*)(ws + WS_SSQ)); } break;
-    case 5: phase_norm(cx, Y, Y + (size_t)TP * DM, XN); break;
-    case 6: { Gemm g{XN, (const bf16_t*)(ws + WS_W3), T, 5632, 1024, 1024, 0, 0};
-        EpiFfnIn e{(bf16_t*)(ws + WS_GP), (bf16_t*)(ws + WS_U)};
-        gemm_phase<EpiFfnIn, false>(cx, lds, g, e, nullptr); } break;
-    case 7: phase_conv<3, 2>(cx, (const bf16_t*)(ws + WS_GP), DFF, DFF, IN(p, I_FFN_CONVW), IN(p, I_FFN_CONVB), (bf16_t*)(ws + WS_U), DFF, IN(p, I_ST_FFNCONV), P_OUT(p) + O_P_FFNCONV, P_OUT(p) + O_S_FFNCONV); break;
-    case 8: { Gemm g{(const bf16_t*)(ws + WS_U), (const bf16_t*)(ws + WS_W4), T, 1024, DFF, DFF, 0, 0};
-        EpiRes e{Y, Y + (size_t)TP * DM, Y};
-        gemm_phase<EpiRes, false>(cx, lds, g, e, nullptr); } break;
-    case 9: phase_norm(cx, Y, Y + (size_t)TP * DM, XN); break;
-    case 10: { Gemm g{XN, (const bf16_t*)(ws + WS_W5), T, 2048, 1024, 1024, 0, 0};
-        EpiLruIn e{(bf16_t*)(ws + WS_GATE), (bf16_t*)(ws + WS_XBP)};
+        EpiRes<true> e{IN(p, I_XP), IN(p, I_XS), XN, SSQ + T};
+        gemm_phase<EpiRes<true>, true>(cx, lds, g, e, SSQ); } break;
+    case 5: case 15: { const int l = ph == 5 ? 0 : 1;
+        Gemm g{XN, (const bf16_t*)(ws + WS_W3) + (size_t)l * 5632 * 1024, T, 5632, 1024, 1024, 0, 0};
+        EpiFfnFused e{(bf16_t*)(ws + WS_H), (bf16_t*)(ws + WS_GH), (bf16_t*)(ws + WS_GT), (bf16_t*)(ws + WS_UH), SSQ + (l == 0 ? T : 3 * T), IN(p, I_FFN_CONVW) + l * 3 * DFF, IN(p, I_FFN_CONVB) + l * DFF};
+        gemm_phase<EpiFfnFused, false>(cx, lds, g, e, nullptr); } break;
+    case 6: case 16: { const int l = ph == 6 ? 0 : 1;
+        phase_ffn_fix(cx, (const bf16_t*)(ws + WS_GH), (const bf16_t*)(ws + WS_GT), (const bf16_t*)(ws + WS_UH), (bf16_t*)(ws + WS_H), IN(p, I_FFN_CONVW) + l * 3 * DFF, IN(p, I_FFN_CONVB) + l * DFF,
+                      IN(p, I_ST_FFNCONV) + l * 8 * 2 * DFF, P_OUT(p) + O_P_FFNCONV + l * 16 * 2 * DFF, P_OUT(p) + O_S_FFNCONV + l * 8 * 2 * DFF); } break;
+    case 7: case 17: { const int l = ph == 7 ? 0 : 1;
+        Gemm g{(const bf16_t*)(ws + WS_H), (const bf16_t*)(ws + WS_W4) + (size_t)l * 1024 * DFF, T, 1024, DFF, DFF, 0, 0};
+        EpiRes<false> e{nullptr, nullptr, XN, SSQ + (l == 0 ? 2 * T : 4 * T)};
+        gemm_phase<EpiRes<false>, false>(cx, lds, g, e, nullptr); } break;
+    case 8: { Gemm g{XN, (const bf16_t*)(ws + WS_W5), T, 2048, 1024, 1024, 0, 0};
+        EpiLruIn e{(bf16_t*)(ws + WS_GATE), (bf16_t*)(ws + WS_XBP), SSQ + 2 * T};
         gemm_phase<EpiLruIn, false>(cx, lds, g, e, nullptr); } break;
-    case 11: phase_conv<4, 3>(cx, (const bf16_t*)(ws + WS_XBP), 1024, 1024, IN(p, I_LRU_CONVW), IN(p, I_LRU_CONVB), (bf16_t*)(ws + WS_XBC2), 1024, IN(p, I_ST_LRUCONV), P_OUT(p) + O_P_LRUCONV, P_OUT(p) + O_S_LRUCONV); break;
-    case 12: { Gemm g{(const bf16_t*)(ws + WS_XBC2), (const bf16_t*)(ws + WS_W6), T, 2048, 256, 1024, 1, 256};
+    case 9: phase_conv<4, 3>(cx, (const bf16_t*)(ws + WS_XBP), 1024, 1024, IN(p, I_LRU_CONVW), IN(p, I_LRU_CONVB), (bf16_t*)(ws + WS_XBC2), 1024, IN(p, I_ST_LRUCONV), P_OUT(p) + O_P_LRUCONV, P_OUT(p) + O_S_LRUCONV); break;
+    case 10: { Gemm g{(const bf16_t*)(ws + WS_XBC2), (const bf16_t*)(ws + WS_W6), T, 2048, 256, 1024, 1, 256};
         EpiLruGate e{(const bf16_t*)(ws + WS_XBC2), (bf16_t*)(ws + WS_LA), (bf16_t*)(ws + WS_UU), IN(p, I_LRU_BA), IN(p, I_LRU_BX), (const float*)(ws + WS_SP)};
         gemm_phase<EpiLruGate, false>(cx, lds, g, e, nullptr); } break;
-    case 13: phase_lru_a(cx, (const bf16_t*)(ws + WS_LA), (const bf16_t*)(ws + WS_UU), (float*)(ws + WS_SL), (float*)(ws + WS_HH)); break;
-    case 14: phase_lru_b(cx, p, (const float*)(ws + WS_SL), (const float*)(ws + WS_HH), (float*)(ws + WS_CIN)); break;
-    case 15: phase_lru_c(cx, (const bf16_t*)(ws + WS_LA), (const bf16_t*)(ws + WS_UU), (const float*)(ws + WS_CIN), (bf16_t*)(ws + WS_GATE)); break;
-    case 16: { Gemm g{(const bf16_t*)(ws + WS_GATE), (const bf16_t*)(ws + WS_W7), T, 1024, 1024, 1024, 0, 0};
-        EpiRes e{Y, Y + (size_t)TP * DM, Y};
-        gemm_phase<EpiRes, false>(cx, lds, g, e, nullptr); } break;
-    case 17: phase_norm(cx, Y, Y + (size_t)TP * DM, XN); break;
-    case 18: { Gemm g{XN, (const bf16_t*)(ws + WS_W3) + (size_t)5632 * 1024, T, 5632, 1024, 1024, 0, 0};
-        EpiFfnIn e{(bf16_t*)(ws + WS_GP), (bf16_t*)(ws + WS_U)};
-        gemm_phase<EpiFfnIn, false>(cx, lds, g, e, nullptr); } break;
-    case 19: phase_conv<3, 2>(cx, (const bf16_t*)(ws + WS_GP), DFF, DFF, IN(p, I_FFN_CONVW) + 3 * DFF, IN(p, I_FFN_CONVB) + DFF, (bf16_t*)(ws + WS_U), DFF, IN(p, I_ST_FFNCONV) + 8 * 2 * DFF, P_OUT(p) + O_P_FFNCONV + 16 * 2 * DFF, P_OUT(p) + O_S_FFNCONV + 8 * 2 * DFF); break;
-    case 20: { Gemm g{(const bf16_t*)(ws + WS_U), (const bf16_t*)(ws + WS_W4) + (size_t)1024 * DFF, T, 1024, DFF, DFF, 0, 0};
-        EpiRes e{Y, Y + (size_t)TP * DM, Y};
-        gemm_phase<EpiRes, false>(cx, lds, g, e, nullptr); } break;
-    case 21: phase_final_norm(cx, Y, IN(p, I_NORM_FINAL)); break;
+    case 11: phase_lru_a(cx, (const bf16_t*)(ws + WS_LA), (const bf16_t*)(ws + WS_UU), (float*)(ws + WS_SL), (float*)(ws + WS_HH)); break;
+    case 12: phase_lru_b(cx, p, (const float*)(ws + WS_SL), (const float*)(ws + WS_HH), (float*)(ws + WS_CIN)); break;
+    case 13: phase_lru_c(cx, (const bf16_t*)(ws + WS_LA), (const bf16_t*)(ws + WS_UU), (const float*)(ws + WS_CIN), (bf16_t*)(ws + WS_GATE)); break;
+    case 14: { Gemm g{(const bf16_t*)(ws + WS_GATE), (const bf16_t*)(ws + WS_W7), T, 1024, 1024, 1024, 0, 0};
+        EpiRes<false> e{nullptr, nullptr, XN, SSQ + 3 * T};
+        gemm_phase<EpiRes<false>, false>(cx, lds, g, e, nullptr); } break;
+    case 18: phase_final_norm(cx, XN, SSQ + 4 * T, IN(p, I_NORM_FINAL), Y); break;
     default: break;
     }
 }
@@ -725,38 +869,40 @@
     extern __shared__ __attribute__((aligned(16))) unsigned char smem[];
     LAS unsigned char* lds = (LAS unsigned char*)smem;
     cg::grid_group grid = cg::this_grid();
+    volatile LAS unsigned* bst = (volatile LAS unsigned*)(lds + 131072 + 1024);
+    if (threadIdx.x == 0) { bst[0] = 0u; bst[1] = 0u; }
+    __syncthreads();
+    const XcdBarrier xb = xcd_barrier_post((unsigned*)(IN(p, 35)) + WS_BAR / 4, bst);
+#ifndef PROBE_K
+#define PROBE_K -1
+#endif
+    bool first = true;
+    if (PROBE_K >= 0) {
+        for (int ph = 0; ph <= PROBE_K; ++ph) { run_phase(p, ph, lds); if (first) { grid.sync(); first = false; } else xcd_barrier(xb); }
+    }
     for (int ph = ph_lo; ph < ph_hi; ++ph) {
         run_phase(p, ph, lds);
-        if (ph + 1 < ph_hi) grid.sync();
-    }
-}
-
-#ifndef MK_MULTI
-#define MK_MULTI 0
-#endif
+        if (ph + 1 < ph_hi) { if (first) { grid.sync(); first = false; } else xcd_barrier(xb); }
+    }
+}
 
 extern "C" void kernel_launch(void* const* d_in, const int* in_sizes, int n_in, void* d_out, int out_size, void* d_ws, size_t ws_size, hipStream_t stream) {
     static int grid = 0;
     if (grid == 0) {
         if (n_in != 34 || (size_t)out_size != O_END || ws_size < WS_NEED) { fprintf(stderr, "kernel_launch: unexpected shapes (n_in %d out %d ws %zu need %zu)\n", n_in, out_size, ws_size, (size_t)WS_NEED); grid = -1; return; }
         int dev = 0, cus = 0, per_cu = 0;
-        hipGetDevice(&dev); hipDeviceGetAttribute(&cus, hipDeviceAttributeMultiprocessorCount, dev);
+        (void)hipGetDevice(&dev); (void)hipDeviceGetAttribute(&cus, hipDeviceAttributeMultiprocessorCount, dev);
         if (hipFuncSetAttribute((const void*)fwd_mega, hipFuncAttributeMaxDynamicSharedMemorySize, LDS_BYTES) != hipSuccess) { fprintf(stderr, "kernel_launch: hipFuncSetAttribute failed\n"); grid = -1; return; }
         if (hipOccupancyMaxActiveBlocksPerMultiprocessor(&per_cu, (const void*)fwd_mega, NTHREADS, LDS_BYTES) != hipSuccess || per_cu < 1) { fprintf(stderr, "kernel_launch: occupancy query says %d\n", per_cu); per_cu = 1; }
         (void)hipGetLastError();
         grid = cus;
     }
     if (grid < 0) return;
+    (void)hipMemsetAsync((unsigned char*)d_ws + WS_BAR, 0, 16384, stream);
     Params p{};
     for (int i = 0; i < 34; ++i) p.ptr[i] = (const float*)d_in[i];
     p.ptr[34] = (const float*)d_out; p.ptr[35] = (const float*)d_ws;
-#if MK_MULTI
-    for (int ph = 0; ph < NPHASE; ++ph) { int lo = ph, hi = ph + 1; void* args[] = {&p, &lo, &hi};
-        hipError_t e = hipLaunchCooperativeKernel((const void*)fwd_mega, dim3(grid), dim3(NTHREADS), args, LDS_BYTES, stream);
-        if (e != hipSuccess) { fprintf(stderr, "launch failed: %s\n", hipGetErrorString(e)); break; } }
-#else
     int lo = 0, hi = NPHASE; void* args[] = {&p, &lo, &hi};
     hipError_t e = hipLaunchCooperativeKernel((const void*)fwd_mega, dim3(grid), dim3(NTHREADS), args, LDS_BYTES, stream);
     if (e != hipSuccess) fprintf(stderr, "cooperative launch failed: %s (grid %d)\n", hipGetErrorString(e), grid);
-#endif
-}
+}
```

New measurement: 6.161 ms. 9.1% less time.
